# Kernel tuning notes

Measured on AMD Instinct MI355X. Metric: run time of the kernel, lower is better.

The kernel has to match this reference:

```python
"""Hybrid diffusion / flow-matching backbone: DEPTH layers of a parallel-branch trunk.

Each layer has two pre-RMSNorm, adaLN-modulated sub-layers with plain residual adds:
  1. token mixing: a single combined input projection feeds two parallel mixers that read the same
     normalised input.
     (A) short gated convolution: W_outA( B * conv3( C * x_in ) ), depthwise centred width-3 conv
         along latent grid rows.
     (B) bidirectional S5-style diagonal complex SSM: channels in groups of 16, each group drives one
         64-dim complex-diagonal state; ZOH discretisation; one associative scan per direction; the
         two directions are summed, then + D*u, GELU, and a GLU that maps to D_MODEL.
     The branches are merged by per-channel sigmoid gates taken from the same input projection.
     One output projection follows.
  2. dense SwiGLU FFN.
Context tokens are an un-noised prefix that uses the same weights and is modulated by c_ctx. They
read only context. Each latent SSM scan starts from the final context state of its own direction.
A final RMSNorm is applied.

Inputs:  x (BATCH, SEQ, D_MODEL), c (BATCH, D_MODEL), ctx (BATCH, CTX_LEN, D_MODEL), c_ctx (D_MODEL,)
         plus per-layer stacked parameters (leading DEPTH axis).
Output:  latent stream (BATCH, SEQ, D_MODEL).
"""
import jax, jax.numpy as jnp
from jax import lax
import numpy as np

D_MODEL = 1024
BATCH = 2
SEQ = 16384
DEPTH = 4

GRID_W = 64
CTX_LEN = 256
D_CONV = D_MODEL // 2
CONV_K = 3
D_SSM = D_MODEL // 2
SSM_GROUP = 16
N_GROUPS = D_SSM // SSM_GROUP
STATE = 64
N_DIR = 2
D_FF = -(-8 * D_MODEL // (3 * 256)) * 256
D_IN_PROJ = 3 * D_CONV + D_SSM + 2 * D_MODEL
SPLITS = [D_CONV, 2 * D_CONV, 3 * D_CONV, 3 * D_CONV + D_SSM, 3 * D_CONV + D_SSM + D_MODEL]
U_LO, U_HI = 3 * D_CONV, 3 * D_CONV + D_SSM
RMS_EPS = 1e-6
DT_MIN, DT_MAX = 1e-3, 1e-1


def rmsnorm(x, g):
    xf = x.astype(jnp.float32)
    y = xf * lax.rsqrt(jnp.mean(xf * xf, axis=-1, keepdims=True) + RMS_EPS)
    return (y * g.astype(jnp.float32)).astype(x.dtype)


def modulate(h, shift, scale):
    return h * (1 + scale) + shift


def conv_centered(z, w):
    pad = CONV_K // 2
    n = z.shape[-2]
    zp = jnp.pad(z, [(0, 0)] * (z.ndim - 2) + [(pad, pad), (0, 0)])
    return sum(lax.slice_in_dim(zp, k, k + n, axis=z.ndim - 2) * w[k] for k in range(CONV_K))


def zoh(lam_re, lam_im, log_dt, b_re, b_im):
    lam_re = lam_re.astype(jnp.float32)
    lam_im = lam_im.astype(jnp.float32)
    dt = jnp.exp(log_dt.astype(jnp.float32))[:, None]
    mag = jnp.exp(lam_re * dt)
    a_re = mag * jnp.cos(lam_im * dt)
    a_im = mag * jnp.sin(lam_im * dt)
    nr, ni = a_re - 1.0, a_im
    den = lam_re * lam_re + lam_im * lam_im
    f_re = (nr * lam_re + ni * lam_im) / den
    f_im = (ni * lam_re - nr * lam_im) / den
    br, bi = b_re.astype(jnp.float32), b_im.astype(jnp.float32)
    bb_re = f_re[..., None] * br - f_im[..., None] * bi
    bb_im = f_re[..., None] * bi + f_im[..., None] * br
    return a_re, a_im, bb_re, bb_im


def _linrec_combine(e1, e2):
    a1r, a1i, b1r, b1i = e1
    a2r, a2i, b2r, b2i = e2
    return (a2r * a1r - a2i * a1i,
            a2r * a1i + a2i * a1r,
            a2r * b1r - a2i * b1i + b2r,
            a2r * b1i + a2i * b1r + b2i)


def ssm_states(u, lam_re, lam_im, log_dt, b_re, b_im, h0):
    bsz, n = u.shape[0], u.shape[1]
    ug = u.astype(jnp.float32).reshape(bsz, n, N_GROUPS, SSM_GROUP)
    states = []
    for d in range(N_DIR):
        reverse = d == 1
        a_re, a_im, bb_re, bb_im = zoh(lam_re[d], lam_im[d], log_dt[d], b_re[d], b_im[d])
        bu_re = jnp.einsum('bngh,gph->bngp', ug, bb_re)
        bu_im = jnp.einsum('bngh,gph->bngp', ug, bb_im)
        if h0 is not None:
            hr, hi = h0[d]
            first = n - 1 if reverse else 0
            bu_re = bu_re.at[:, first].add(a_re * hr - a_im * hi)
            bu_im = bu_im.at[:, first].add(a_re * hi + a_im * hr)
        ar = jnp.broadcast_to(a_re, bu_re.shape)
        ai = jnp.broadcast_to(a_im, bu_re.shape)
        _, _, s_re, s_im = lax.associative_scan(
            _linrec_combine, (ar, ai, bu_re, bu_im), reverse=reverse, axis=1)
        states.append((s_re, s_im))
    return states


def final_states(states):
    (fr, fi), (br, bi) = states
    return [(fr[:, -1], fi[:, -1]), (br[:, 0], bi[:, 0])]


def ssm_readout(states, u, c_re, c_im, d_skip):
    bsz, n = u.shape[0], u.shape[1]
    y = u.astype(jnp.float32) * d_skip.astype(jnp.float32)
    for d, (s_re, s_im) in enumerate(states):
        yd = (jnp.einsum('bngp,ghp->bngh', s_re, c_re[d].astype(jnp.float32))
              - jnp.einsum('bngp,ghp->bngh', s_im, c_im[d].astype(jnp.float32)))
        y = y + yd.reshape(bsz, n, D_SSM)
    return y.astype(u.dtype)


def mixer(h, lp, rows, h0):
    z = h @ lp['w_in'] + lp['b_in']
    g_b, g_c, x_in, u, gate_a, gate_b = jnp.split(z, SPLITS, axis=-1)
    v = g_c * x_in
    if rows is None:
        v = conv_centered(v, lp['conv_w'])
    else:
        bsz, n, ch = v.shape
        v = conv_centered(v.reshape(bsz, rows, GRID_W, ch), lp['conv_w']).reshape(bsz, n, ch)
    y_a = (g_b * v) @ lp['w_out_a']
    states = ssm_states(u, lp['lam_re'], lp['lam_im'], lp['log_dt'], lp['b_re'], lp['b_im'], h0)
    s = jax.nn.gelu(ssm_readout(states, u, lp['c_re'], lp['c_im'], lp['d_skip']))
    glu_v, glu_g = jnp.split(s @ lp['w_glu'] + lp['b_glu'], 2, axis=-1)
    y_b = glu_v * jax.nn.sigmoid(glu_g)
    merged = jax.nn.sigmoid(gate_a) * y_a + jax.nn.sigmoid(gate_b) * y_b
    return merged @ lp['w_o'], states


def swiglu(h, w_in, w_out):
    g, u = jnp.split(h @ w_in, 2, axis=-1)
    return (jax.nn.silu(g) * u) @ w_out


def setup_inputs(seed: int = 0) -> dict:
    key = jax.random.key(seed)
    ks = jax.random.split(key, 32)
    f32 = jnp.float32
    nrm = lambda k, shape, s: jax.random.normal(k, shape, f32) * s
    n_idx = jnp.arange(STATE, dtype=f32)
    lam_re = -0.5 + nrm(ks[10], (DEPTH, N_DIR, N_GROUPS, STATE), 0.01)
    lam_im = jnp.pi * n_idx + nrm(ks[11], (DEPTH, N_DIR, N_GROUPS, STATE), 0.01)
    log_dt = jax.random.uniform(ks[12], (DEPTH, N_DIR, N_GROUPS), f32,
                                np.log(DT_MIN).astype(np.float32), np.log(DT_MAX).astype(np.float32))
    return {
        "x": nrm(ks[0], (BATCH, SEQ, D_MODEL), 1.0),
        "c": nrm(ks[1], (BATCH, D_MODEL), 1.0),
        "ctx": nrm(ks[2], (BATCH, CTX_LEN, D_MODEL), 1.0),
        "c_ctx": nrm(ks[3], (D_MODEL,), 1.0),
        "w_mod": nrm(ks[4], (DEPTH, D_MODEL, 6 * D_MODEL), 0.5 * D_MODEL ** -0.5),
        "b_mod": nrm(ks[5], (DEPTH, 6 * D_MODEL), 0.01),
        "norm1_g": 1.0 + nrm(ks[6], (DEPTH, D_MODEL), 0.02),
        "norm2_g": 1.0 + nrm(ks[7], (DEPTH, D_MODEL), 0.02),
        "w_in": nrm(ks[8], (DEPTH, D_MODEL, D_IN_PROJ), D_MODEL ** -0.5),
        "b_in": nrm(ks[9], (DEPTH, D_IN_PROJ), 0.01),
        "conv_w": nrm(ks[13], (DEPTH, CONV_K, D_CONV), CONV_K ** -0.5),
        "w_out_a": nrm(ks[14], (DEPTH, D_CONV, D_MODEL), D_CONV ** -0.5),
        "lam_re": lam_re,
        "lam_im": lam_im,
        "log_dt": log_dt,
        "b_re": nrm(ks[15], (DEPTH, N_DIR, N_GROUPS, STATE, SSM_GROUP), (2 * SSM_GROUP) ** -0.5),
        "b_im": nrm(ks[16], (DEPTH, N_DIR, N_GROUPS, STATE, SSM_GROUP), (2 * SSM_GROUP) ** -0.5),
        "c_re": nrm(ks[17], (DEPTH, N_DIR, N_GROUPS, SSM_GROUP, STATE), (2 * STATE) ** -0.5),
        "c_im": nrm(ks[18], (DEPTH, N_DIR, N_GROUPS, SSM_GROUP, STATE), (2 * STATE) ** -0.5),
        "d_skip": nrm(ks[19], (DEPTH, D_SSM), 1.0),
        "w_glu": nrm(ks[20], (DEPTH, D_SSM, 2 * D_MODEL), D_SSM ** -0.5),
        "b_glu": nrm(ks[21], (DEPTH, 2 * D_MODEL), 0.01),
        "w_o": nrm(ks[22], (DEPTH, D_MODEL, D_MODEL), D_MODEL ** -0.5),
        "w_ff_in": nrm(ks[23], (DEPTH, D_MODEL, 2 * D_FF), D_MODEL ** -0.5),
        "w_ff_out": nrm(ks[24], (DEPTH, D_FF, D_MODEL), D_FF ** -0.5),
        "final_g": 1.0 + nrm(ks[25], (D_MODEL,), 0.02),
    }


def reference(x, c, ctx, c_ctx, w_mod, b_mod, norm1_g, norm2_g, w_in, b_in, conv_w, w_out_a,
              lam_re, lam_im, log_dt, b_re, b_im, c_re, c_im, d_skip, w_glu, b_glu, w_o,
              w_ff_in, w_ff_out, final_g):
    rows = x.shape[1] // GRID_W
    silu_c = jax.nn.silu(c)
    silu_cc = jax.nn.silu(c_ctx)
    for l in range(DEPTH):
        last = l == DEPTH - 1
        lp = {'w_in': w_in[l], 'b_in': b_in[l], 'conv_w': conv_w[l], 'w_out_a': w_out_a[l],
              'lam_re': lam_re[l], 'lam_im': lam_im[l], 'log_dt': log_dt[l],
              'b_re': b_re[l], 'b_im': b_im[l], 'c_re': c_re[l], 'c_im': c_im[l],
              'd_skip': d_skip[l], 'w_glu': w_glu[l], 'b_glu': b_glu[l], 'w_o': w_o[l]}
        sh1, sc1, g1, sh2, sc2, g2 = [m[:, None, :] for m in
                                      jnp.split(silu_c @ w_mod[l] + b_mod[l], 6, axis=-1)]
        n_ctx_mod = 2 if last else 6
        modc = jnp.split(silu_cc @ w_mod[l][:, :n_ctx_mod * D_MODEL]
                         + b_mod[l][:n_ctx_mod * D_MODEL], n_ctx_mod, axis=-1)
        hc = modulate(rmsnorm(ctx, norm1_g[l]), modc[0], modc[1])
        if last:
            u_ctx = hc @ w_in[l][:, U_LO:U_HI] + b_in[l][U_LO:U_HI]
            ctx_states = ssm_states(u_ctx, lp['lam_re'], lp['lam_im'], lp['log_dt'],
                                    lp['b_re'], lp['b_im'], None)
        else:
            out_c, ctx_states = mixer(hc, lp, None, None)
        h0 = final_states(ctx_states)
        h = modulate(rmsnorm(x, norm1_g[l]), sh1, sc1)
        out, _ = mixer(h, lp, rows, h0)
        x = x + g1 * out
        x = x + g2 * swiglu(modulate(rmsnorm(x, norm2_g[l]), sh2, sc2), w_ff_in[l], w_ff_out[l])
        if not last:
            ctx = ctx + modc[2] * out_c
            ctx = ctx + modc[5] * swiglu(modulate(rmsnorm(ctx, norm2_g[l]), modc[3], modc[4]),
                                         w_ff_in[l], w_ff_out[l])
    return rmsnorm(x, final_g)
```

## Files before the change

### kernel.hip

```cpp
#include <hip/hip_runtime.h>
#include <hip/hip_cooperative_groups.h>
#include <cstdio>
#include <cstdint>
namespace cg = cooperative_groups;

#ifndef ONLY_SP
#define ONLY_SP -1
#endif
#ifndef MK_COOP
#define MK_COOP 1
#endif

#define LAS __attribute__((address_space(3)))
typedef unsigned short bf16_t;
typedef short bf16x8 __attribute__((ext_vector_type(8)));
typedef float f32x4 __attribute__((ext_vector_type(4)));
typedef unsigned u32x4 __attribute__((ext_vector_type(4)));

constexpr int D = 1024, SEQ = 16384, NLAT = 32768, CTXL = 256, NCTX = 512, TR = NLAT + NCTX  ;
constexpr int DEPTH = 4, DC = 512, DS = 512, NG = 32, NP = 64, DFF = 2816, DIN = 4096;
constexpr int NCH = TR / 64  , NCHP = 768, UROWS = NCHP * 64;
constexpr float RMS_EPS = 1e-6f;

constexpr size_t al(size_t x) { return (x + 4095) & ~(size_t)4095; }
constexpr size_t WS_ROWSS = 0;
constexpr size_t WS_MOD = al(WS_ROWSS + (size_t)TR * 16 * 4);
constexpr size_t WS_GSV = al(WS_MOD + (size_t)4 * 3 * 6144 * 4);
constexpr size_t WS_CIN = al(WS_GSV + (size_t)4 * 4 * 3 * 1024 * 4);
constexpr size_t WS_CFF = al(WS_CIN + (size_t)3 * 4096 * 4);
constexpr size_t WS_APOW = al(WS_CFF + (size_t)3 * 5632 * 4);
constexpr size_t WS_BBAR = al(WS_APOW + (size_t)4 * 2 * 32 * 65 * 64 * 2 * 4);
constexpr size_t WS_KC = al(WS_BBAR + (size_t)4 * 2 * 32 * 64 * 16 * 2 * 4);
constexpr size_t WS_WG = al(WS_KC + (size_t)32 * 127 * 256 * 2 + 8192);
constexpr size_t WS_MG = al(WS_WG + (size_t)32 * 256 * 1024 * 2);
constexpr size_t WS_SLOC = al(WS_MG + (size_t)32 * 1024 * 256 * 2);
constexpr size_t WS_SIN = al(WS_SLOC + (size_t)32 * NCHP * 256 * 4);
constexpr size_t WS_CTXX = al(WS_SIN + (size_t)32 * NCHP * 256 * 2);
constexpr size_t WS_WT = al(WS_CTXX + (size_t)NCTX * D * 4);
constexpr size_t WT_IN = 0, WT_OUTA = WT_IN + (size_t)DIN * D * 2, WT_GLU = WT_OUTA + (size_t)D * DC * 2, WT_O = WT_GLU + (size_t)2048 * DS * 2,
                 WT_FFIN = WT_O + (size_t)D * D * 2, WT_FFOUT = WT_FFIN + (size_t)2 * DFF * D * 2, WT_END = WT_FFOUT + (size_t)D * DFF * 2;
constexpr size_t WS_XS = al(WS_WT + WT_END);
constexpr size_t WS_YB = al(WS_XS + (size_t)TR * D * 2);
constexpr size_t WS_GB = al(WS_YB + (size_t)TR * D * 2);
constexpr size_t WS_V = al(WS_GB + (size_t)TR * DC * 2);
constexpr size_t WS_U = al(WS_V + (size_t)TR * DC * 2);
constexpr size_t WS_S = al(WS_U + (size_t)NG * UROWS * 16 * 2);
constexpr size_t WS_SGA = al(WS_S + (size_t)TR * DS * 2);
constexpr size_t WS_OVL_END = al(WS_SGA + (size_t)TR * D * 2);
constexpr size_t WS_HID = WS_GB;
static_assert(WS_HID + (size_t)TR * DFF * 2 <= WS_OVL_END, "hid overlay");
constexpr size_t WS_END = WS_OVL_END;
static_assert(WS_END <= (size_t)512 * 1024 * 1024, "workspace");

constexpr int LDS_BYTES = 147456;

__device__ __forceinline__ unsigned f2bf(float f) { unsigned u = __builtin_bit_cast(unsigned, f); return (u + 0x7fffu + ((u >> 16) & 1u)) >> 16; }
__device__ __forceinline__ unsigned pk2(float lo, float hi) { return f2bf(lo) | (f2bf(hi) << 16); }
__device__ __forceinline__ float bflo(unsigned w) { return __builtin_bit_cast(float, w << 16); }
__device__ __forceinline__ float bfhi(unsigned w) { return __builtin_bit_cast(float, w & 0xffff0000u); }
__device__ __forceinline__ float sigm(float x) { return __builtin_amdgcn_rcpf(1.0f + __expf(-x)); }
__device__ __forceinline__ float wave_sum(float v) {
#pragma unroll
    for (int o = 1; o < 64; o <<= 1) v += __shfl_xor(v, o);
    return v;
}
__device__ __forceinline__ void sincos_cw(float x, float& s, float& c) {
    const float q = rintf(x * 0.63661977236758134f);
    float r = fmaf(-q, 1.5703125f, x);
    r = fmaf(-q, 4.837512969970703125e-4f, r);
    r = fmaf(-q, 7.54978995489188e-8f, r);
    const float r2 = r * r;
    float sp = fmaf(r2, 2.7557319e-6f, -1.9841270e-4f); sp = fmaf(sp, r2, 8.3333333e-3f); sp = fmaf(sp, r2, -1.6666667e-1f); sp = fmaf(sp * r2, r, r);
    float cp = fmaf(r2, -2.7557319e-7f, 2.4801587e-5f); cp = fmaf(cp, r2, -1.3888889e-3f); cp = fmaf(cp, r2, 4.1666667e-2f); cp = fmaf(cp, r2, -0.5f); cp = fmaf(cp, r2, 1.0f);
    const int qi = (int)q & 3;
    const float ss = (qi & 1) ? cp : sp, cc = (qi & 1) ? sp : cp;
    s = (qi & 2) ? -ss : ss; c = ((qi + 1) & 2) ? -cc : cc;
}

namespace pg8 {
constexpr int BM = 256, BK = 64, HALF = 128, HTB = HALF * BK * 2, STAGE_BYTES = 8 * HTB, NXCD = 8, WGM = 8;
__host__ __device__ __forceinline__ int lds_byte(int r, int c) { const int st = (r >> 4) * 2 + (c >> 5), rr = r & 15, cc = c & 31, ob = rr * 64 + cc * 2; return st * 1024 + (ob ^ (((ob >> 9) & 1) << 5)); }
__host__ __device__ __forceinline__ void stage_rc(int b, int& R, int& C) { const int st = b / 1024, sb = b % 1024, swz = sb ^ (((sb >> 9) & 1) << 5); R = (st >> 1) * 16 + swz / 64; C = (st & 1) * 32 + (swz % 64) / 2; }
__host__ __device__ __forceinline__ int perm32(int rho) { const int n = rho >> 4, i = rho & 15; return 8 * (i >> 2) + 4 * n + (i & 3); }

struct Unit { int pm, pn, g; };
struct Seg { const char* A; const char* B; int tA, tB, gA, gB, hA, hB, kA, kB; };

struct Order {
    int nM, nN, nwg, G, c, grouped;
    __device__ void init(int nM_, int nN_, int nG_, int G_, int c_) { nM = nM_; nN = nN_; grouped = nG_ > 1; nwg = nM * nN * nG_; G = G_; c = c_; }
    __device__ bool next(int i, Unit& u) const {
        const long L = (long)i * G + c; if (L >= nwg) return false;
        if (grouped) { const int per = nM * nN; u.g = (int)L / per; const int r = (int)L % per; u.pm = r % nM; u.pn = r / nM; return true; }
        int wgid = (int)L; { const int q = nwg / NXCD, r = nwg % NXCD, xcd = wgid % NXCD, off = wgid / NXCD; wgid = (xcd < r ? xcd * (q + 1) : r * (q + 1) + (xcd - r) * q) + off; }
        const int nig = WGM * nN, gid = wgid / nig, fm = gid * WGM, gsz = (nM - fm) < WGM ? (nM - fm) : WGM;
        u.pm = fm + ((wgid % nig) % gsz); u.pn = (wgid % nig) / gsz; u.g = 0; return true;
    }
};

struct Voff { unsigned a0, a1, b0, b1; };
__device__ __forceinline__ Voff voff_plain(int tid, int ldaB, int ldbB) {
    Voff v; int R, C;
    stage_rc(tid * 16, R, C); { const int Rb = (R & ~31) + perm32(R & 31); v.a0 = (unsigned)(R * ldaB + C * 2); v.b0 = (unsigned)(Rb * ldbB + C * 2); }
    stage_rc(tid * 16 + 8192, R, C); { const int Rb = (R & ~31) + perm32(R & 31); v.a1 = (unsigned)(R * ldaB + C * 2); v.b1 = (unsigned)(Rb * ldbB + C * 2); }
    return v;
}

#define EPI_ARGS const f32x4 (&acc)[2][2][4][2], const pg8::Unit& u, int wr, int wc, int fr, int fq

template <class Epi, bool TWOSEG>
__device__ __forceinline__ void gemm_phase(LAS unsigned char* lds, const Seg s0, const Seg s1, const int nt0, const int nt_in, const Voff v0_in, const Voff v1_in, const Order& S, const Epi& E, const int tid) {
    int nt = nt_in; asm volatile("" : "+s"(nt));
    const int wid = __builtin_amdgcn_readfirstlane(tid >> 6), lane = tid & 63, wr = wid >> 2, wc = wid & 3, fr = lane & 15, fq = lane >> 4;
    const unsigned ldsw = (unsigned)wid * 1024u;
    const int aoff = lds_byte(wr * 64 + fr, fq * 8), boff = lds_byte(wc * 32 + fr, fq * 8);
#define PG8_SA(b, h) (((b) * 2 + (h)) * HTB)
#define PG8_SB(b, h) ((4 + (b) * 2 + (h)) * HTB)
#define PG8_SEG1(t) (TWOSEG && (t) >= nt0)
#define PG8_UA(u, t) (PG8_SEG1(t) ? (s1.A + (long long)((u).g * s1.gA + (u).pm * s1.tA + ((t) - nt0) * s1.kA)) : (s0.A + (long long)((u).g * s0.gA + (u).pm * s0.tA + (t) * s0.kA)))
#define PG8_UB(u, t) (PG8_SEG1(t) ? (s1.B + (long long)((u).g * s1.gB + (u).pn * s1.tB + ((t) - nt0) * s1.kB)) : (s0.B + (long long)((u).g * s0.gB + (u).pn * s0.tB + (t) * s0.kB)))
#define PG8_HA(t) (PG8_SEG1(t) ? s1.hA : s0.hA)
#define PG8_HB(t) (PG8_SEG1(t) ? s1.hB : s0.hB)
#define PG8_STG(bufoff, gptr, o0, o1) do { \
        __builtin_amdgcn_global_load_lds((const unsigned*)((gptr) + (o0)), (LAS unsigned*)(lds + (bufoff) + ldsw), 16, 0, 0); \
        __builtin_amdgcn_global_load_lds((const unsigned*)((gptr) + (o1)), (LAS unsigned*)(lds + (bufoff) + ldsw + 8192), 16, 0, 0); } while (0)
#define PG8_STG_A(bufoff, gptr, t) do { const bool s_ = PG8_SEG1(t); PG8_STG(bufoff, gptr, s_ ? v1.a0 : v0.a0, s_ ? v1.a1 : v0.a1); } while (0)
#define PG8_STG_B(bufoff, gptr, t) do { const bool s_ = PG8_SEG1(t); PG8_STG(bufoff, gptr, s_ ? v1.b0 : v0.b0, s_ ? v1.b1 : v0.b1); } while (0)
#define PG8_LDA(dst, b, h) do { _Pragma("unroll") for (int m = 0; m < 4; ++m) _Pragma("unroll") for (int k = 0; k < 2; ++k) dst[m][k] = *(const LAS bf16x8*)(lds + PG8_SA(b, h) + aoff + m * 2048 + k * 1024); } while (0)
#define PG8_LDB(dst, b, h) do { _Pragma("unroll") for (int n = 0; n < 2; ++n) _Pragma("unroll") for (int k = 0; k < 2; ++k) dst[n][k] = *(const LAS bf16x8*)(lds + PG8_SB(b, h) + boff + n * 2048 + k * 1024); } while (0)
#define PG8_MMA(ai, bj, At, Bt) do { __builtin_amdgcn_s_setprio(1); _Pragma("unroll") for (int m = 0; m < 4; ++m) _Pragma("unroll") for (int n = 0; n < 2; ++n) _Pragma("unroll") for (int k = 0; k < 2; ++k) \
        acc[ai][bj][m][n] = __builtin_amdgcn_mfma_f32_16x16x32_bf16(Bt[n][k], At[m][k], acc[ai][bj][m][n], 0, 0, 0); __builtin_amdgcn_s_setprio(0); } while (0)
#define PG8_WAIT_V(n) asm volatile("s_waitcnt vmcnt(" #n ")" ::: "memory")
#define PG8_WAIT_L(n) asm volatile("s_waitcnt lgkmcnt(" #n ")" ::: "memory")
#define PG8_BAR __builtin_amdgcn_s_barrier()
#define PG8_SCHED __builtin_amdgcn_sched_barrier(0)
    Unit cur, nxt; int ui = 0;
    if (!S.next(0, cur)) return;
    f32x4 acc[2][2][4][2];
#pragma unroll
    for (int a = 0; a < 2; ++a)
#pragma unroll
        for (int b = 0; b < 2; ++b)
#pragma unroll
            for (int m = 0; m < 4; ++m)
#pragma unroll
                for (int n = 0; n < 2; ++n) acc[a][b][m][n] = (f32x4){0.f, 0.f, 0.f, 0.f};
    bf16x8 At[4][2], B0[2][2], B1[2][2];
    Voff v0 = v0_in, v1 = v1_in;
    asm volatile("" : "+v"(v0.a0), "+v"(v0.a1), "+v"(v0.b0), "+v"(v0.b1));
    if (TWOSEG) asm volatile("" : "+v"(v1.a0), "+v"(v1.a1), "+v"(v1.b0), "+v"(v1.b1));
    {
        const char* cA0 = PG8_UA(cur, 0); const char* cB0 = PG8_UB(cur, 0); const char* cA1 = PG8_UA(cur, 1); const char* cB1 = PG8_UB(cur, 1);
        PG8_STG_B(PG8_SB(0, 0), cB0, 0); PG8_STG_A(PG8_SA(0, 0), cA0, 0); PG8_STG_B(PG8_SB(0, 1), cB0 + PG8_HB(0), 0); PG8_STG_A(PG8_SA(0, 1), cA0 + PG8_HA(0), 0);
        if (wr == 1) PG8_BAR;
        PG8_WAIT_V(4); PG8_BAR;
        PG8_STG_B(PG8_SB(1, 0), cB1, 1); PG8_STG_A(PG8_SA(1, 0), cA1, 1); PG8_STG_B(PG8_SB(1, 1), cB1 + PG8_HB(1), 1);
        PG8_WAIT_V(6); PG8_BAR;
    }
    for (;;) {
        const bool has_next = S.next(ui + 1, nxt);
        Unit nu; nu.pm = has_next ? nxt.pm : cur.pm; nu.pn = has_next ? nxt.pn : cur.pn; nu.g = has_next ? nxt.g : cur.g;
#pragma clang loop unroll(disable)
        for (int t = 0; t < nt; t += 2) {
            const bool last = (t == nt - 2);
            const int t1 = t + 1, t2 = last ? 0 : t + 2, t3 = t2 + 1;
            Unit u2; u2.pm = last ? nu.pm : cur.pm; u2.pn = last ? nu.pn : cur.pn; u2.g = last ? nu.g : cur.g;
            const char* a1 = PG8_UA(cur, t1);
            const char* a2 = PG8_UA(u2, t2); const char* b2 = PG8_UB(u2, t2);
            const char* a3 = PG8_UA(u2, t3); const char* b3 = PG8_UB(u2, t3);
            PG8_LDB(B0, 0, 0); PG8_SCHED; PG8_LDA(At, 0, 0); PG8_STG_A(PG8_SA(1, 1), a1 + PG8_HA(t1), t1);
            PG8_WAIT_L(8); PG8_BAR; PG8_WAIT_L(0); PG8_MMA(0, 0, At, B0); PG8_BAR; PG8_SCHED;
            PG8_LDB(B1, 0, 1); PG8_STG_B(PG8_SB(0, 0), b2, t2);
            PG8_BAR; PG8_WAIT_L(0); PG8_MMA(0, 1, At, B1); PG8_BAR;
            PG8_LDA(At, 0, 1); PG8_STG_A(PG8_SA(0, 0), a2, t2);
            PG8_BAR; PG8_WAIT_L(0); PG8_MMA(1, 0, At, B0); PG8_BAR; PG8_SCHED;
            PG8_STG_B(PG8_SB(0, 1), b2 + PG8_HB(t2), t2);
            PG8_WAIT_V(6); PG8_BAR; PG8_MMA(1, 1, At, B1); PG8_BAR;
            PG8_LDB(B0, 1, 0); PG8_SCHED; PG8_LDA(At, 1, 0); PG8_STG_A(PG8_SA(0, 1), a2 + PG8_HA(t2), t2);
            PG8_WAIT_L(8); PG8_BAR; PG8_WAIT_L(0); PG8_MMA(0, 0, At, B0); PG8_BAR; PG8_SCHED;
            PG8_LDB(B1, 1, 1); PG8_STG_B(PG8_SB(1, 0), b3, t3);
            PG8_BAR; PG8_WAIT_L(0); PG8_MMA(0, 1, At, B1); PG8_BAR;
            PG8_LDA(At, 1, 1); PG8_STG_A(PG8_SA(1, 0), a3, t3);
            PG8_BAR; PG8_WAIT_L(0); PG8_MMA(1, 0, At, B0); PG8_BAR; PG8_SCHED;
            PG8_STG_B(PG8_SB(1, 1), b3 + PG8_HB(t3), t3);
            PG8_WAIT_V(6); PG8_BAR; PG8_MMA(1, 1, At, B1); PG8_BAR;
        }
        E(acc, cur, wr, wc, fr, fq);
        if (!has_next) break;
#pragma unroll
        for (int a = 0; a < 2; ++a)
#pragma unroll
            for (int b = 0; b < 2; ++b)
#pragma unroll
                for (int m = 0; m < 4; ++m)
#pragma unroll
                    for (int n = 0; n < 2; ++n) acc[a][b][m][n] = (f32x4){0.f, 0.f, 0.f, 0.f};
        cur = nxt; ++ui;
    }
    PG8_WAIT_V(0);
    if (wr == 0) PG8_BAR;
    PG8_BAR;
#undef PG8_SA
#undef PG8_SB
#undef PG8_SEG1
#undef PG8_UA
#undef PG8_UB
#undef PG8_HA
#undef PG8_HB
#undef PG8_STG
#undef PG8_STG_A
#undef PG8_STG_B
#undef PG8_LDA
#undef PG8_LDB
#undef PG8_MMA
#undef PG8_WAIT_V
#undef PG8_WAIT_L
#undef PG8_BAR
#undef PG8_SCHED
}
}

struct Args { const float* in[26]; float* out; unsigned char* ws; int ph_lo, ph_hi, coop, pad; };

struct Ctx {
    const float* const* in; float* out; unsigned char* ws; LAS unsigned char* lds;
    int tid, lane, wave, G, bid;
};
#define WSP(T, off) ((T*)(C.ws + (off)))
__device__ __forceinline__ int sid_of_pm(int pm) { return pm < 64 ? 0 : (pm < 128 ? 1 : 2); }
__device__ __forceinline__ int sid_of_row(int r) { return r < SEQ ? 0 : (r < NLAT ? 1 : 2); }

struct F8 { f32x4 lo, hi; };
__device__ __forceinline__ F8 ld8(const float* p) { F8 r; r.lo = *(const f32x4*)p; r.hi = *(const f32x4*)(p + 4); return r; }
__device__ __forceinline__ void st8bf(bf16_t* p, const float (&v)[8]) { u32x4 w; w.x = pk2(v[0], v[1]); w.y = pk2(v[2], v[3]); w.z = pk2(v[4], v[5]); w.w = pk2(v[6], v[7]); *(u32x4*)p = w; }
__device__ __forceinline__ void ld8bf(const bf16_t* p, float (&v)[8]) { const u32x4 w = *(const u32x4*)p; v[0] = bflo(w.x); v[1] = bfhi(w.x); v[2] = bflo(w.y); v[3] = bfhi(w.y); v[4] = bflo(w.z); v[5] = bfhi(w.z); v[6] = bflo(w.w); v[7] = bfhi(w.w); }
#define ACC8(dst, ai, bj, m) do { _Pragma("unroll") for (int j_ = 0; j_ < 4; ++j_) { dst[j_] = acc[ai][bj][m][0][j_]; dst[4 + j_] = acc[ai][bj][m][1][j_]; } } while (0)
#define F8ARR(dst, f) do { _Pragma("unroll") for (int j_ = 0; j_ < 4; ++j_) { dst[j_] = (f).lo[j_]; dst[4 + j_] = (f).hi[j_]; } } while (0)
__device__ __forceinline__ float rstd_of(const float* rowss, int row) {
    const f32x4* p = (const f32x4*)(rowss + (size_t)row * 16); const f32x4 a = p[0], b = p[1], c = p[2], d = p[3];
    const float s = ((a[0] + a[1]) + (a[2] + a[3])) + ((b[0] + b[1]) + (b[2] + b[3])) + ((c[0] + c[1]) + (c[2] + c[3])) + ((d[0] + d[1]) + (d[2] + d[3]));
    return rsqrtf(s * (1.0f / 1024.0f) + RMS_EPS);
}

struct EpiIn {
    const float* rowss; const float* cin; bf16_t *gb, *v, *uu, *sga, *sgb;
    __device__ __forceinline__ void operator()(EPI_ARGS) const {
        const int sid = sid_of_pm(u.pm), lc = wc * 32 + 8 * fq, pn = u.pn;
        float c0[8], c1[8];
        { const F8 a = ld8(cin + sid * DIN + pn * 256 + lc), b = ld8(cin + sid * DIN + pn * 256 + 128 + lc); F8ARR(c0, a); F8ARR(c1, b); }
#pragma unroll
        for (int ai = 0; ai < 2; ++ai)
#pragma unroll
            for (int m = 0; m < 4; ++m) {
                const int row = u.pm * 256 + ai * 128 + wr * 64 + m * 16 + fr;
                const float rs = rstd_of(rowss, row);
                float z0[8], z1[8]; ACC8(z0, ai, 0, m); ACC8(z1, ai, 1, m);
#pragma unroll
                for (int j = 0; j < 8; ++j) { z0[j] = fmaf(rs, z0[j], c0[j]); z1[j] = fmaf(rs, z1[j], c1[j]); }
                if (pn < 2) { st8bf(gb + (size_t)row * DC + pn * 256 + lc, z0); st8bf(gb + (size_t)row * DC + pn * 256 + 128 + lc, z1); }
                else if (pn < 6) {
#pragma unroll
                    for (int j = 0; j < 8; ++j) z0[j] *= z1[j];
                    st8bf(v + (size_t)row * DC + (pn - 2) * 128 + lc, z0); }
                else if (pn < 8) {
                    const int col0 = (pn - 6) * 256 + lc, col1 = col0 + 128;
                    st8bf(uu + ((size_t)(col0 >> 4) * UROWS + row) * 16 + (col0 & 8), z0);
                    st8bf(uu + ((size_t)(col1 >> 4) * UROWS + row) * 16 + (col1 & 8), z1); }
                else {
#pragma unroll
                    for (int j = 0; j < 8; ++j) { z0[j] = sigm(z0[j]); z1[j] = sigm(z1[j]); }
                    bf16_t* dst = (pn < 12) ? (sga + (size_t)row * D + (pn - 8) * 256 + lc) : (sgb + (size_t)row * D + (pn - 12) * 256 + lc);
                    st8bf(dst, z0); st8bf(dst + 128, z1); }
                asm volatile("" ::: "memory");
            }
    }
};
struct EpiSloc {
    float* sloc;
    __device__ __forceinline__ void operator()(EPI_ARGS) const {
        const int lc = wc * 32 + 8 * fq;
#pragma unroll
        for (int ai = 0; ai < 2; ++ai)
#pragma unroll
            for (int m = 0; m < 4; ++m) {
                const int ch = u.pm * 256 + ai * 128 + wr * 64 + m * 16 + fr;
                if (ch < NCH) {
                    float* dst = sloc + ((size_t)u.g * NCHP + ch) * 256 + lc;
                    *(f32x4*)(dst) = acc[ai][0][m][0]; *(f32x4*)(dst + 4) = acc[ai][0][m][1];
                    *(f32x4*)(dst + 128) = acc[ai][1][m][0]; *(f32x4*)(dst + 132) = acc[ai][1][m][1]; }
                asm volatile("" ::: "memory");
            }
    }
};
struct EpiSsm {
    const bf16_t* uu; const float* dskip; bf16_t* s;
    __device__ __forceinline__ void operator()(EPI_ARGS) const {
        const int lc = wc * 32 + 8 * fq;
#pragma unroll
        for (int bj = 0; bj < 2; ++bj) {
            const int n = u.pn * 256 + bj * 128 + lc, t = n >> 4, hh = n & 8;
            float dk[8]; { const F8 a = ld8(dskip + u.g * 16 + hh); F8ARR(dk, a); }
#pragma unroll
            for (int ai = 0; ai < 2; ++ai)
#pragma unroll
                for (int m = 0; m < 4; ++m) {
                    const int ch = u.pm * 256 + ai * 128 + wr * 64 + m * 16 + fr;
                    if (ch < NCH) {
                        const int tok = ch * 64 + t;
                        float y[8], uv[8]; ACC8(y, ai, bj, m); ld8bf(uu + ((size_t)u.g * UROWS + tok) * 16 + hh, uv);
#pragma unroll
                        for (int j = 0; j < 8; ++j) { const float x = fmaf(dk[j], uv[j], y[j]); y[j] = x * sigm(1.5957691216f * (x + 0.044715f * x * x * x)); }
                        st8bf(s + (size_t)tok * DS + u.g * 16 + hh, y); }
                    asm volatile("" ::: "memory");
                }
        }
    }
};
struct EpiGlu {
    const float* bglu; bf16_t* yb;
    __device__ __forceinline__ void operator()(EPI_ARGS) const {
        const int lc = wc * 32 + 8 * fq, col = u.pn * 128 + lc;
        float bv[8], bg[8]; { const F8 a = ld8(bglu + col), b = ld8(bglu + 1024 + col); F8ARR(bv, a); F8ARR(bg, b); }
#pragma unroll
        for (int ai = 0; ai < 2; ++ai)
#pragma unroll
            for (int m = 0; m < 4; ++m) {
                const int row = u.pm * 256 + ai * 128 + wr * 64 + m * 16 + fr;
                float vv[8], gg[8], sg[8]; ACC8(vv, ai, 0, m); ACC8(gg, ai, 1, m);
                bf16_t* p = yb + (size_t)row * D + col; ld8bf(p, sg);
#pragma unroll
                for (int j = 0; j < 8; ++j) vv[j] = sg[j] * (vv[j] + bv[j]) * sigm(gg[j] + bg[j]);
                st8bf(p, vv);
                asm volatile("" ::: "memory");
            }
    }
};
struct EpiMerge {
    const bf16_t* sga; bf16_t* yb;
    __device__ __forceinline__ void operator()(EPI_ARGS) const {
        const int lc = wc * 32 + 8 * fq;
#pragma unroll
        for (int ai = 0; ai < 2; ++ai)
#pragma unroll
            for (int m = 0; m < 4; ++m) {
                const int row = u.pm * 256 + ai * 128 + wr * 64 + m * 16 + fr;
#pragma unroll
                for (int bj = 0; bj < 2; ++bj) {
                    const size_t o = (size_t)row * D + u.pn * 256 + bj * 128 + lc;
                    float ya[8], a[8], b[8]; ACC8(ya, ai, bj, m); ld8bf(sga + o, a); ld8bf(yb + o, b);
#pragma unroll
                    for (int j = 0; j < 8; ++j) ya[j] = fmaf(a[j], ya[j], b[j]);
                    st8bf(yb + o, ya); }
                asm volatile("" ::: "memory");
            }
    }
};
struct EpiRes {
    float* xlat; float* xctx; const float* gate; const float* gsn; bf16_t* xs; float* rowss; int emit;
    __device__ __forceinline__ void operator()(EPI_ARGS) const {
        const int sid = sid_of_pm(u.pm), lc = wc * 32 + 8 * fq;
        float ss[2][4];
#pragma unroll
        for (int ai = 0; ai < 2; ++ai)
#pragma unroll
            for (int m = 0; m < 4; ++m) ss[ai][m] = 0.f;
#pragma unroll
        for (int bj = 0; bj < 2; ++bj) {
            const int col = u.pn * 256 + bj * 128 + lc;
            float gt[8], gs[8]; { const F8 a = ld8(gate + sid * D + col); F8ARR(gt, a); }
            if (emit) { const F8 b = ld8(gsn + sid * D + col); F8ARR(gs, b); } else {
#pragma unroll
                for (int j = 0; j < 8; ++j) gs[j] = 0.f; }
#pragma unroll
            for (int ai = 0; ai < 2; ++ai)
#pragma unroll
                for (int m = 0; m < 4; ++m) {
                    const int row = u.pm * 256 + ai * 128 + wr * 64 + m * 16 + fr;
                    float* xp = (row < NLAT ? xlat + (size_t)row * D : xctx + (size_t)(row - NLAT) * D) + col;
                    float y[8], x[8]; ACC8(y, ai, bj, m); { const F8 a = ld8(xp); F8ARR(x, a); }
                    float q = 0.f;
#pragma unroll
                    for (int j = 0; j < 8; ++j) { x[j] = fmaf(gt[j], y[j], x[j]); q = fmaf(x[j], x[j], q); }
                    *(f32x4*)xp = (f32x4){x[0], x[1], x[2], x[3]}; *(f32x4*)(xp + 4) = (f32x4){x[4], x[5], x[6], x[7]};
                    if (emit) {
#pragma unroll
                        for (int j = 0; j < 8; ++j) x[j] *= gs[j];
                        st8bf(xs + (size_t)row * D + col, x); }
                    ss[ai][m] += q;
                    asm volatile("" ::: "memory");
                }
        }
        if (emit) {
#pragma unroll
            for (int ai = 0; ai < 2; ++ai)
#pragma unroll
                for (int m = 0; m < 4; ++m) {
                    float q = ss[ai][m]; q += __shfl_xor(q, 16); q += __shfl_xor(q, 32);
                    const int row = u.pm * 256 + ai * 128 + wr * 64 + m * 16 + fr;
                    if (fq == 0) rowss[(size_t)row * 16 + u.pn * 4 + wc] = q; }
        }
    }
};
struct EpiFf {
    const float* rowss; const float* cff; bf16_t* hid;
    __device__ __forceinline__ void operator()(EPI_ARGS) const {
        const int sid = sid_of_pm(u.pm), lc = wc * 32 + 8 * fq;
        float c0[8], c1[8];
        { const F8 a = ld8(cff + sid * 2 * DFF + u.pn * 256 + lc), b = ld8(cff + sid * 2 * DFF + u.pn * 256 + 128 + lc); F8ARR(c0, a); F8ARR(c1, b); }
#pragma unroll
        for (int ai = 0; ai < 2; ++ai)
#pragma unroll
            for (int m = 0; m < 4; ++m) {
                const int row = u.pm * 256 + ai * 128 + wr * 64 + m * 16 + fr;
                const float rs = rstd_of(rowss, row);
                float g[8], uu[8]; ACC8(g, ai, 0, m); ACC8(uu, ai, 1, m);
#pragma unroll
                for (int j = 0; j < 8; ++j) { const float gg = fmaf(rs, g[j], c0[j]), uv = fmaf(rs, uu[j], c1[j]); g[j] = gg * sigm(gg) * uv; }
                st8bf(hid + (size_t)row * DFF + u.pn * 128 + lc, g);
                asm volatile("" ::: "memory");
            }
    }
};

template <int MAP  >
__device__ __forceinline__ int colmap(int v) {
    if (MAP == 1) { if (v >= 512 && v < 1536) { const int q = (v - 512) >> 8, r = (v - 512) & 255; return r < 128 ? 512 + 128 * q + r : 1024 + 128 * q + (r - 128); } return v; }
    if (MAP == 2) { const int q = v >> 8, r = v & 255; return r < 128 ? 128 * q + r : DFF + 128 * q + (r - 128); }
    return v;
}
template <int MAP, bool SILU>
__device__ __forceinline__ void gemv3_item(Ctx& C, int item, const float* W, int ldw, const float* v0, const float* v1, const float* v2, const float* bias, float* out, int ostride) {
    LAS float* red = (LAS float*)C.lds;
    const int vcol = item * 64 + C.lane, oc = colmap<MAP>(vcol);
    float a0 = 0.f, a1 = 0.f, a2 = 0.f;
    const int k0 = C.wave * 128;
#pragma unroll 8
    for (int k = k0; k < k0 + 128; ++k) {
        const float w = W[(size_t)k * ldw + oc];
        float x0 = v0[k], x1 = v1[k], x2 = v2[k];
        if (SILU) { x0 *= sigm(x0); x1 *= sigm(x1); x2 *= sigm(x2); }
        a0 = fmaf(x0, w, a0); a1 = fmaf(x1, w, a1); a2 = fmaf(x2, w, a2);
    }
    red[(C.wave * 3 + 0) * 64 + C.lane] = a0; red[(C.wave * 3 + 1) * 64 + C.lane] = a1; red[(C.wave * 3 + 2) * 64 + C.lane] = a2;
    __syncthreads();
    if (C.tid < 192) {
        const int s = C.tid >> 6, l = C.tid & 63; float r = 0.f;
#pragma unroll
        for (int w = 0; w < 8; ++w) r += red[(w * 3 + s) * 64 + l];
        const int vc = item * 64 + l, o2 = colmap<MAP>(vc);
        out[(size_t)s * ostride + vc] = r + (bias ? bias[o2] : 0.f);
    }
    __syncthreads();
}

template <int MAP  >
__device__ __forceinline__ int vrow_of(int n) {
    if (MAP == 1) { if (n >= 512 && n < 1024) { const int q = (n - 512) >> 7, r = (n - 512) & 127; return 512 + 256 * q + r; }
                    if (n >= 1024 && n < 1536) { const int q = (n - 1024) >> 7, r = (n - 1024) & 127; return 512 + 256 * q + 128 + r; } return n; }
    if (MAP == 2) { return n < 1024 ? 256 * (n >> 7) + (n & 127) : 256 * ((n - 1024) >> 7) + 128 + ((n - 1024) & 127); }
    if (MAP == 3) { return n < DFF ? 256 * (n >> 7) + (n & 127) : 256 * ((n - DFF) >> 7) + 128 + ((n - DFF) & 127); }
    return n;
}
template <int MAP>
__device__ __forceinline__ void transpose_item(const float* W, int K, int N, bf16_t* WT, LAS float* scr, int item, int lane) {
    const int nblk = N / 32, kb = item / nblk, nb = item % nblk, k0 = 64 * kb, n0 = 32 * nb;
#pragma unroll 8
    for (int i = 0; i < 32; ++i) { const int kk = 2 * i + (lane >> 5); scr[kk * 33 + (lane & 31)] = W[(size_t)(k0 + kk) * N + n0 + (lane & 31)]; }
    asm volatile("s_waitcnt lgkmcnt(0)" ::: "memory");
    const int c = lane & 7;
#pragma unroll
    for (int j = 0; j < 4; ++j) { const int n = (lane >> 3) + 8 * j; const LAS float* s = scr + (8 * c) * 33 + n;
        u32x4 o; o.x = pk2(s[0 * 33], s[1 * 33]); o.y = pk2(s[2 * 33], s[3 * 33]); o.z = pk2(s[4 * 33], s[5 * 33]); o.w = pk2(s[6 * 33], s[7 * 33]);
        *(u32x4*)(WT + (size_t)vrow_of<MAP>(n0 + n) * K + k0 + 8 * c) = o; }
    asm volatile("s_waitcnt lgkmcnt(0)" ::: "memory");
}

__device__ __forceinline__ void phase_p0(Ctx& C) {
    float* mod = WSP(float, WS_MOD);
    const float* c0 = C.in[1]; const float* c1 = C.in[1] + D; const float* cc = C.in[3];
    for (int it = C.bid; it < DEPTH * 96; it += C.G) {
        const int l = it / 96, item = it % 96;
        gemv3_item<0, true>(C, item, C.in[4] + (size_t)l * D * 6144, 6144, c0, c1, cc, C.in[5] + (size_t)l * 6144, mod + (size_t)l * 3 * 6144, 6144);
    }
    float* apow = WSP(float, WS_APOW); float* bbar = WSP(float, WS_BBAR);
    const int gt = C.bid * 512 + C.tid, GT = C.G * 512;
    for (int i = gt; i < DEPTH * 2 * NG * 65 * NP; i += GT) {
        const int p = i & 63, e = (i >> 6) % 65, ldg = (i >> 6) / 65;
        const float dt = expf(C.in[14][ldg]);
        const float lr = C.in[12][ldg * 64 + p], li = C.in[13][ldg * 64 + p];
        const float mag = expf((float)e * lr * dt); float s, c; sincos_cw((float)e * (li * dt), s, c);
        apow[(size_t)i * 2] = mag * c; apow[(size_t)i * 2 + 1] = mag * s;
    }
    for (int i = gt; i < DEPTH * 2 * NG * NP; i += GT) {
        const int ldg = i >> 6;
        const float dt = expf(C.in[14][ldg]);
        const float lr = C.in[12][i], li = C.in[13][i];
        const float mag = expf(lr * dt); float s, c; sincos_cw(li * dt, s, c);
        const float ar = mag * c, ai = mag * s, nr = ar - 1.0f, ni = ai, den = lr * lr + li * li;
        const float fr = (nr * lr + ni * li) / den, fi = (ni * lr - nr * li) / den;
        const float* br = C.in[15] + (size_t)i * 16; const float* bi = C.in[16] + (size_t)i * 16;
#pragma unroll
        for (int h = 0; h < 16; ++h) { const float x = br[h], y = bi[h]; bbar[((size_t)i * 16 + h) * 2] = fr * x - fi * y; bbar[((size_t)i * 16 + h) * 2 + 1] = fr * y + fi * x; }
    }
}

__device__ __forceinline__ void phase_prep(Ctx& C, int l) {
    const float* mod = WSP(float, WS_MOD) + (size_t)l * 3 * 6144;
    {
        LAS float* scr = (LAS float*)(C.lds + 8192 + C.wave * 8448);
        unsigned char* wt = C.ws + WS_WT;
        const int gw = C.bid * 8 + C.wave, NGW = C.G * 8;
        constexpr int I0 = 16 * 128, I1 = 8 * 32, I2 = 8 * 64, I3 = 16 * 32, I4 = 16 * 176, I5 = 44 * 32;
        for (int it = gw; it < I0 + I1 + I2 + I3 + I4 + I5; it += NGW) {
            int r = it;
            if (r < I0) { transpose_item<1>(C.in[8] + (size_t)l * D * DIN, D, DIN, (bf16_t*)(wt + WT_IN), scr, r, C.lane); continue; } r -= I0;
            if (r < I1) { transpose_item<0>(C.in[11] + (size_t)l * DC * D, DC, D, (bf16_t*)(wt + WT_OUTA), scr, r, C.lane); continue; } r -= I1;
            if (r < I2) { transpose_item<2>(C.in[20] + (size_t)l * DS * 2048, DS, 2048, (bf16_t*)(wt + WT_GLU), scr, r, C.lane); continue; } r -= I2;
            if (r < I3) { transpose_item<0>(C.in[22] + (size_t)l * D * D, D, D, (bf16_t*)(wt + WT_O), scr, r, C.lane); continue; } r -= I3;
            if (r < I4) { transpose_item<3>(C.in[23] + (size_t)l * D * 2 * DFF, D, 2 * DFF, (bf16_t*)(wt + WT_FFIN), scr, r, C.lane); continue; } r -= I4;
            transpose_item<0>(C.in[24] + (size_t)l * DFF * D, DFF, D, (bf16_t*)(wt + WT_FFOUT), scr, r, C.lane);
        }
        __syncthreads();
    }
    for (int it = C.bid; it < 64 + 88; it += C.G) {
        if (it < 64) gemv3_item<1, false>(C, it, C.in[8] + (size_t)l * D * DIN, DIN, mod + 0, mod + 6144, mod + 2 * 6144, C.in[9] + (size_t)l * DIN, WSP(float, WS_CIN), DIN);
        else gemv3_item<2, false>(C, it - 64, C.in[23] + (size_t)l * D * 2 * DFF, 2 * DFF, mod + 3072, mod + 6144 + 3072, mod + 2 * 6144 + 3072, nullptr, WSP(float, WS_CFF), 2 * DFF);
    }
    const int gt = C.bid * 512 + C.tid, GT = C.G * 512;
    if (l == 0) {
        float* gsv = WSP(float, WS_GSV); const float* modall = WSP(float, WS_MOD);
        for (int i = gt; i < DEPTH * 4 * 3 * D; i += GT) {
            const int k = i & 1023, sid = (i >> 10) % 3, w = ((i >> 10) / 3) & 3, ll = (i >> 10) / 12;
            const float* mv = modall + ((size_t)ll * 3 + sid) * 6144;
            float r;
            if (w == 0) r = C.in[6][ll * D + k] * (1.0f + mv[1024 + k]);
            else if (w == 1) r = C.in[7][ll * D + k] * (1.0f + mv[4096 + k]);
            else if (w == 2) r = mv[2048 + k];
            else r = mv[5120 + k];
            gsv[i] = r;
        }
    }
    const float* apow = WSP(float, WS_APOW) + (size_t)l * 2 * NG * 65 * NP * 2;
    const float* bbar = WSP(float, WS_BBAR) + (size_t)l * 2 * NG * NP * 16 * 2;
    const float* cre = C.in[17] + (size_t)l * 2 * NG * 16 * NP; const float* cim = C.in[18] + (size_t)l * 2 * NG * 16 * NP;
    {
        bf16_t* kc = WSP(bf16_t, WS_KC);
        for (int it2 = C.bid; it2 < (NG * 127 + 1) / 2; it2 += C.G) {
            const int it = it2 * 2 + (C.tid >> 8);
            if (it < NG * 127) {
                const int g = it / 127, dd = it % 127, d = dd - 63, ho = (C.tid >> 4) & 15, hi = C.tid & 15;
                float val = 0.f;
#pragma unroll
                for (int dir = 0; dir < 2; ++dir) {
                    if ((dir == 0 && d >= 0) || (dir == 1 && d <= 0)) {
                        const int e = d < 0 ? -d : d;
                        const float* ap = apow + ((size_t)(dir * NG + g) * 65 + e) * NP * 2;
                        const float* bb = bbar + (size_t)(dir * NG + g) * NP * 32 + hi * 2;
                        const float* cr = cre + ((size_t)(dir * NG + g) * 16 + ho) * NP; const float* ci = cim + ((size_t)(dir * NG + g) * 16 + ho) * NP;
                        for (int p = 0; p < NP; ++p) {
                            const float pr = ap[p * 2], pi = ap[p * 2 + 1], br = bb[p * 32], bi = bb[p * 32 + 1];
                            const float er = pr * br - pi * bi, ei = pr * bi + pi * br;
                            val += cr[p] * er - ci[p] * ei;
                        }
                    }
                }
                kc[(size_t)it * 256 + ho * 16 + hi] = (bf16_t)f2bf(val);
            }
        }
    }
    {
        bf16_t* wg = WSP(bf16_t, WS_WG);
        for (int i = gt; i < NG * 256 * 64; i += GT) {
            const int j = i & 63, n = (i >> 6) & 255, g = i >> 14, dir = n >> 7, ri = (n >> 6) & 1, p = n & 63, e = dir ? j : 63 - j;
            const float* ap = apow + (((size_t)(dir * NG + g) * 65 + e) * NP + p) * 2; const float pr = ap[0], pi = ap[1];
            const float* bb = bbar + ((size_t)(dir * NG + g) * NP + p) * 32;
            float o[16];
#pragma unroll
            for (int h = 0; h < 16; ++h) { const float br = bb[h * 2], bi = bb[h * 2 + 1]; o[h] = ri ? (pr * bi + pi * br) : (pr * br - pi * bi); }
            u32x4 w0, w1; w0.x = pk2(o[0], o[1]); w0.y = pk2(o[2], o[3]); w0.z = pk2(o[4], o[5]); w0.w = pk2(o[6], o[7]);
            w1.x = pk2(o[8], o[9]); w1.y = pk2(o[10], o[11]); w1.z = pk2(o[12], o[13]); w1.w = pk2(o[14], o[15]);
            u32x4* dst = (u32x4*)(wg + ((size_t)g * 256 + n) * 1024 + j * 16); dst[0] = w0; dst[1] = w1;
        }
    }
    {
        bf16_t* mg = WSP(bf16_t, WS_MG);
        for (int i = gt; i < NG * 1024 * 32; i += GT) {
            const int kc8 = i & 31, n = (i >> 5) & 1023, g = i >> 15, t = n >> 4, ho = n & 15, k0 = kc8 * 8, dir = k0 >> 7, ri = (k0 >> 6) & 1, p0 = k0 & 63, e = dir ? 64 - t : t + 1;
            const float* ap = apow + (((size_t)(dir * NG + g) * 65 + e) * NP + p0) * 2;
            const float* cr = cre + ((size_t)(dir * NG + g) * 16 + ho) * NP + p0; const float* ci = cim + ((size_t)(dir * NG + g) * 16 + ho) * NP + p0;
            float o[8];
#pragma unroll
            for (int q = 0; q < 8; ++q) { const float pr = ap[q * 2], pi = ap[q * 2 + 1]; o[q] = ri ? -(cr[q] * pi + ci[q] * pr) : (cr[q] * pr - ci[q] * pi); }
            st8bf(mg + ((size_t)g * 1024 + n) * 256 + k0, o);
        }
    }
    if (l == 0) {
        const float* modall = WSP(float, WS_MOD);
        const int gw = C.bid * 8 + C.wave, NGW = C.G * 8;
        for (int row = gw; row < TR; row += NGW) {
            const int sid = sid_of_row(row);
            const float* src = row < NLAT ? C.in[0] + (size_t)row * D : C.in[2] + (size_t)(row - NLAT) * D;
            float* dst = row < NLAT ? C.out + (size_t)row * D : WSP(float, WS_CTXX) + (size_t)(row - NLAT) * D;
            bf16_t* xs = WSP(bf16_t, WS_XS) + (size_t)row * D;
            float q = 0.f;
#pragma unroll
            for (int j = 0; j < 4; ++j) {
                const int k = j * 256 + C.lane * 4;
                const f32x4 x = *(const f32x4*)(src + k), ng = *(const f32x4*)(C.in[6] + k), sc = *(const f32x4*)(modall + (size_t)sid * 6144 + 1024 + k);
                *(f32x4*)(dst + k) = x; q += (x[0] * x[0] + x[1] * x[1]) + (x[2] * x[2] + x[3] * x[3]);
                const unsigned w0 = pk2(x[0] * ng[0] * (1.f + sc[0]), x[1] * ng[1] * (1.f + sc[1])), w1 = pk2(x[2] * ng[2] * (1.f + sc[2]), x[3] * ng[3] * (1.f + sc[3]));
                *(unsigned long long*)(xs + k) = (unsigned long long)w0 | ((unsigned long long)w1 << 32);
            }
            q = wave_sum(q);
            if (C.lane < 16) WSP(float, WS_ROWSS)[(size_t)row * 16 + C.lane] = C.lane == 0 ? q : 0.f;
        }
    }
}

__device__ __forceinline__ void phase_conv(Ctx& C, int l) {
    const float* cw = C.in[10] + (size_t)l * 3 * DC;
    bf16_t* gb = WSP(bf16_t, WS_GB); const bf16_t* v = WSP(bf16_t, WS_V);
    const int gt = C.bid * 512 + C.tid, GT = C.G * 512;
    for (int i = gt; i < TR * 64; i += GT) {
        const int row = i >> 6, c8 = (i & 63) * 8;
        const bool lat = row < NLAT; const int pos = lat ? (row & 63) : ((row - NLAT) & 255), lastp = lat ? 63 : 255;
        float a[8], b[8], c[8], g[8], w0[8], w1[8], w2[8];
        ld8bf(v + (size_t)row * DC + c8, b);
        if (pos > 0) ld8bf(v + (size_t)(row - 1) * DC + c8, a); else {
#pragma unroll
            for (int j = 0; j < 8; ++j) a[j] = 0.f; }
        if (pos < lastp) ld8bf(v + (size_t)(row + 1) * DC + c8, c); else {
#pragma unroll
            for (int j = 0; j < 8; ++j) c[j] = 0.f; }
        ld8bf(gb + (size_t)row * DC + c8, g);
        { const F8 x = ld8(cw + c8), y = ld8(cw + DC + c8), z = ld8(cw + 2 * DC + c8); F8ARR(w0, x); F8ARR(w1, y); F8ARR(w2, z); }
#pragma unroll
        for (int j = 0; j < 8; ++j) g[j] *= (w0[j] * a[j] + w1[j] * b[j] + w2[j] * c[j]);
        st8bf(gb + (size_t)row * DC + c8, g);
    }
}

__device__ __forceinline__ void phase_scan(Ctx& C, int l) {
    const int i = C.bid * 512 + C.tid;
    if (i >= 2 * 2 * NG * NP) return;
    const int p = i & 63, g = (i >> 6) & 31, dir = (i >> 11) & 1, b = i >> 12;
    const float* ap = WSP(float, WS_APOW) + ((((size_t)(l * 2 + dir) * NG + g) * 65 + 64) * NP + p) * 2;
    const float ar = ap[0], ai = ap[1];
    const float* sl = WSP(float, WS_SLOC) + (size_t)g * NCHP * 256 + dir * 128 + p;
    bf16_t* so = WSP(bf16_t, WS_SIN) + (size_t)g * NCHP * 256 + dir * 128 + p;
    float sr = 0.f, si = 0.f;
    for (int st = 0; st < 260; ++st) {
        int ch;
        if (dir == 0) ch = st < 4 ? 512 + 4 * b + st : 256 * b + (st - 4);
        else ch = st < 4 ? 512 + 4 * b + 3 - st : 256 * b + 255 - (st - 4);
        so[(size_t)ch * 256] = (bf16_t)f2bf(sr); so[(size_t)ch * 256 + 64] = (bf16_t)f2bf(si);
        const float lr = sl[(size_t)ch * 256], li = sl[(size_t)ch * 256 + 64];
        const float nr = ar * sr - ai * si + lr, ni = ar * si + ai * sr + li;
        sr = nr; si = ni;
    }
}

__device__ __forceinline__ void phase_final(Ctx& C) {
    const int gw = C.bid * 8 + C.wave, NGW = C.G * 8;
    const float* fg = C.in[25];
    for (int row = gw; row < NLAT; row += NGW) {
        float* xr = C.out + (size_t)row * D; f32x4 x[4]; float q = 0.f;
#pragma unroll
        for (int j = 0; j < 4; ++j) { x[j] = *(const f32x4*)(xr + j * 256 + C.lane * 4); q += (x[j][0] * x[j][0] + x[j][1] * x[j][1]) + (x[j][2] * x[j][2] + x[j][3] * x[j][3]); }
        q = wave_sum(q); const float rs = rsqrtf(q * (1.0f / 1024.0f) + RMS_EPS);
#pragma unroll
        for (int j = 0; j < 4; ++j) { const f32x4 g = *(const f32x4*)(fg + j * 256 + C.lane * 4); *(f32x4*)(xr + j * 256 + C.lane * 4) = x[j] * rs * g; }
    }
}

template <class Epi>
__device__ __forceinline__ void gemm_plain(Ctx& C, const bf16_t* A, const bf16_t* Bt, int M, int N, int K, const Epi& E) {
    pg8::Seg s; s.A = (const char*)A; s.B = (const char*)Bt; s.tA = 256 * K * 2; s.tB = 256 * K * 2; s.gA = 0; s.gB = 0; s.hA = 128 * K * 2; s.hB = 128 * K * 2; s.kA = 128; s.kB = 128;
    const pg8::Voff v = pg8::voff_plain(C.tid, K * 2, K * 2);
    pg8::Order S; S.init(M / 256, N / 256, 1, C.G, C.bid);
    pg8::gemm_phase<Epi, false>(C.lds, s, s, K / 64, K / 64, v, v, S, E, C.tid);
}

constexpr int PH_PER_LAYER = 10, N_PHASES = 1 + DEPTH * PH_PER_LAYER + 1;

__global__ void __launch_bounds__(512, 2) mega(Args args) {
    extern __shared__ __attribute__((aligned(16))) unsigned char lds_raw[];
    Ctx C;
    C.in = args.in; C.out = args.out; C.ws = args.ws; C.lds = (LAS unsigned char*)lds_raw;
    C.G = gridDim.x; C.bid = blockIdx.x;

    for (int ph = args.ph_lo; ph < args.ph_hi; ++ph) {
        { int t_ = threadIdx.x; asm volatile("" : "+v"(t_)); C.tid = t_; C.lane = t_ & 63; C.wave = __builtin_amdgcn_readfirstlane(t_ >> 6); }
        if (ph == 0) phase_p0(C);
        else if (ph == N_PHASES - 1) phase_final(C);
        else {
            const int l = (ph - 1) / PH_PER_LAYER, sp = (ph - 1) % PH_PER_LAYER;
            unsigned char* wt = C.ws + WS_WT;
            switch ((ONLY_SP >= 0) ? ONLY_SP : sp) {
            case 0: phase_prep(C, l); break;
            case 1: {
                EpiIn E{WSP(float, WS_ROWSS), WSP(float, WS_CIN), WSP(bf16_t, WS_GB), WSP(bf16_t, WS_V), WSP(bf16_t, WS_U), WSP(bf16_t, WS_SGA), WSP(bf16_t, WS_YB)};
                gemm_plain(C, WSP(bf16_t, WS_XS), (const bf16_t*)(wt + WT_IN), TR, DIN, D, E);
            } break;
            case 2: {
                pg8::Seg s; s.A = (const char*)WSP(bf16_t, WS_U); s.B = (const char*)WSP(bf16_t, WS_WG);
                s.tA = 256 * 1024 * 2; s.gA = UROWS * 16 * 2; s.hA = 128 * 1024 * 2; s.kA = 128;
                s.tB = 0; s.gB = 256 * 1024 * 2; s.hB = 128 * 1024 * 2; s.kB = 128;
                const pg8::Voff v = pg8::voff_plain(C.tid, 2048, 2048);
                pg8::Order S; S.init(3, 1, NG, C.G, C.bid);
                EpiSloc E{WSP(float, WS_SLOC)};
                pg8::gemm_phase<EpiSloc, false>(C.lds, s, s, 16, 16, v, v, S, E, C.tid);
                phase_conv(C, l);
            } break;
            case 3: phase_scan(C, l); break;
            case 4: {
                pg8::Seg s0, s1;
                s0.A = (const char*)WSP(bf16_t, WS_U); s0.tA = 256 * 1024 * 2; s0.gA = UROWS * 16 * 2; s0.hA = 128 * 1024 * 2; s0.kA = 128;
                s0.B = (const char*)WSP(bf16_t, WS_KC) + 2 * 63 * 256 - 1536; s0.tB = 8192; s0.gB = 127 * 256 * 2; s0.hB = 4096; s0.kB = -2048;
                s1.A = (const char*)WSP(bf16_t, WS_SIN); s1.tA = 256 * 256 * 2; s1.gA = NCHP * 256 * 2; s1.hA = 128 * 256 * 2; s1.kA = 128;
                s1.B = (const char*)WSP(bf16_t, WS_MG); s1.tB = 256 * 256 * 2; s1.gB = 1024 * 256 * 2; s1.hB = 128 * 256 * 2; s1.kB = 128;
                pg8::Voff v0 = pg8::voff_plain(C.tid, 2048, 32), v1 = pg8::voff_plain(C.tid, 512, 512);
                {
                    int R, Cc; pg8::stage_rc(C.tid * 16, R, Cc); int Rb = (R & ~31) + pg8::perm32(R & 31);
                    v0.b0 = (unsigned)(Rb * 32 - (Cc >> 4) * 512 + (Cc & 15) * 2 + 1536);
                    pg8::stage_rc(C.tid * 16 + 8192, R, Cc); Rb = (R & ~31) + pg8::perm32(R & 31);
                    v0.b1 = (unsigned)(Rb * 32 - (Cc >> 4) * 512 + (Cc & 15) * 2 + 1536);
                }
                pg8::Order S; S.init(3, 4, NG, C.G, C.bid);
                EpiSsm E{WSP(bf16_t, WS_U), C.in[19] + (size_t)l * DS, WSP(bf16_t, WS_S)};
                pg8::gemm_phase<EpiSsm, true>(C.lds, s0, s1, 16, 20, v0, v1, S, E, C.tid);
            } break;
            case 5: {
                EpiGlu E{C.in[21] + (size_t)l * 2048, WSP(bf16_t, WS_YB)};
                gemm_plain(C, WSP(bf16_t, WS_S), (const bf16_t*)(wt + WT_GLU), TR, 2048, DS, E);
            } break;
            case 6: {
                EpiMerge E{WSP(bf16_t, WS_SGA), WSP(bf16_t, WS_YB)};
                gemm_plain(C, WSP(bf16_t, WS_GB), (const bf16_t*)(wt + WT_OUTA), TR, D, DC, E);
            } break;
            case 7: {
                const float* gsv = WSP(float, WS_GSV) + (size_t)l * 4 * 3 * D;
                EpiRes E{C.out, WSP(float, WS_CTXX), gsv + 2 * 3 * D, gsv + 1 * 3 * D, WSP(bf16_t, WS_XS), WSP(float, WS_ROWSS), 1};
                gemm_plain(C, WSP(bf16_t, WS_YB), (const bf16_t*)(wt + WT_O), TR, D, D, E);
            } break;
            case 8: {
                EpiFf E{WSP(float, WS_ROWSS), WSP(float, WS_CFF), WSP(bf16_t, WS_HID)};
                gemm_plain(C, WSP(bf16_t, WS_XS), (const bf16_t*)(wt + WT_FFIN), TR, 2 * DFF, D, E);
            } break;
            case 9: {
                const int ln = l + 1 < DEPTH ? l + 1 : l;
                const float* gsv = WSP(float, WS_GSV);
                EpiRes E{C.out, WSP(float, WS_CTXX), gsv + ((size_t)l * 4 + 3) * 3 * D, gsv + ((size_t)ln * 4 + 0) * 3 * D, WSP(bf16_t, WS_XS), WSP(float, WS_ROWSS), l + 1 < DEPTH ? 1 : 0};
                gemm_plain(C, WSP(bf16_t, WS_HID), (const bf16_t*)(wt + WT_FFOUT), TR, D, DFF, E);
            } break;
            }
        }
        if (ph + 1 < args.ph_hi) {
            if (args.coop) cg::this_grid().sync();
        }
    }
}

extern "C" void kernel_launch(void* const* d_in, const int* in_sizes, int n_in, void* d_out, int out_size, void* d_ws, size_t ws_size, hipStream_t stream) {
    static int grid = 0;
    if (grid == 0) {
        if (n_in != 26 || out_size != NLAT * D || ws_size < WS_END) { fprintf(stderr, "kernel_launch: unexpected shapes (n_in %d out %d ws %zu need %zu)\n", n_in, out_size, ws_size, (size_t)WS_END); grid = -1; return; }
        if (hipFuncSetAttribute((const void*)mega, hipFuncAttributeMaxDynamicSharedMemorySize, LDS_BYTES) != hipSuccess) { fprintf(stderr, "hipFuncSetAttribute failed\n"); grid = -1; return; }
        int dev = 0, cus = 0, per_cu = 0;
        hipGetDevice(&dev); hipDeviceGetAttribute(&cus, hipDeviceAttributeMultiprocessorCount, dev);
        hipOccupancyMaxActiveBlocksPerMultiprocessor(&per_cu, (const void*)mega, 512, LDS_BYTES);
        (void)hipGetLastError();
        if (per_cu < 1) fprintf(stderr, "occupancy query says %d blocks per CU\n", per_cu);
        grid = cus > 0 ? cus : 256;
    }
    if (grid < 0) return;
    Args a{};
    for (int i = 0; i < 26; ++i) a.in[i] = (const float*)d_in[i];
    a.out = (float*)d_out; a.ws = (unsigned char*)d_ws; a.pad = 0;
#if MK_COOP
    a.ph_lo = 0; a.ph_hi = N_PHASES; a.coop = 1;
    void* kargs[] = {&a};
    hipError_t e = hipLaunchCooperativeKernel((const void*)mega, dim3(grid), dim3(512), kargs, LDS_BYTES, stream);
    if (e != hipSuccess) fprintf(stderr, "cooperative launch failed: %s (grid %d)\n", hipGetErrorString(e), grid);
#else
    for (int ph = 0; ph < N_PHASES; ++ph) {
        a.ph_lo = ph; a.ph_hi = ph + 1; a.coop = 0;
        hipLaunchKernelGGL(mega, dim3(grid), dim3(512), LDS_BYTES, stream, a);
    }
#endif
}
```

Baseline: 8.270 ms.

## Add hierarchical XCD grid barrier, split prep phase, trim last-layer GEMM rows

Measured after the change: 6.780 ms. 1.22x faster.

```diff
diff --git a/kernel.hip b/kernel.hip
--- a/kernel.hip
+++ b/kernel.hip
@@ -4,9 +4,19 @@
 #include <cstdint>
 namespace cg = cooperative_groups;
 
+#ifndef PROBE_EMPTY
+#define PROBE_EMPTY 0
+#endif
+#ifndef EPI_FENCE
+#define EPI_FENCE
+#endif
 #ifndef ONLY_SP
 #define ONLY_SP -1
 #endif
+#ifndef PROBE_SP
+#define PROBE_SP -2
+#endif
+#define PROBE_REP 4
 #ifndef MK_COOP
 #define MK_COOP 1
 #endif
@@ -23,7 +33,8 @@
 constexpr float RMS_EPS = 1e-6f;
 
 constexpr size_t al(size_t x) { return (x + 4095) & ~(size_t)4095; }
-constexpr size_t WS_ROWSS = 0;
+constexpr size_t WS_BAR = 0;
+constexpr size_t WS_ROWSS = 16384;
 constexpr size_t WS_MOD = al(WS_ROWSS + (size_t)TR * 16 * 4);
 constexpr size_t WS_GSV = al(WS_MOD + (size_t)4 * 3 * 6144 * 4);
 constexpr size_t WS_CIN = al(WS_GSV + (size_t)4 * 4 * 3 * 1024 * 4);
@@ -75,6 +86,68 @@
     const int qi = (int)q & 3;
     const float ss = (qi & 1) ? cp : sp, cc = (qi & 1) ? sp : cp;
     s = (qi & 2) ? -ss : ss; c = ((qi + 1) & 2) ? -cc : cc;
+}
+
+
+#define XB_TMO      128
+#define XB_XCNT(j)  (256  + 64 * (j))
+#define XB_XSUB(j)  (1280 + 64 * (j))
+#define XB_XGEN(j)  (2304 + 64 * (j))
+#define XB_TOP      3328
+#define XB_TOPGEN   3392
+#define XCD_BAR_WORDS 3456
+#define XB_SPIN_CAP (1u << 18)
+__device__ __forceinline__ unsigned xb_ld(unsigned* p)              { return __hip_atomic_load(p, __ATOMIC_RELAXED, __HIP_MEMORY_SCOPE_AGENT); }
+__device__ __forceinline__ unsigned xb_add(unsigned* p, unsigned v) { return __hip_atomic_fetch_add(p, v, __ATOMIC_RELAXED, __HIP_MEMORY_SCOPE_AGENT); }
+__device__ __forceinline__ unsigned xb_xcc_id() { return (unsigned)__builtin_amdgcn_s_getreg((3 << 11) | 20) & 0xFu; }
+#define XB_SPIN(cond, bar) do { unsigned _sp = 0; while (cond) { __builtin_amdgcn_s_sleep(1); \
+    if ((++_sp & 255u) == 0u) { if (xb_ld(&(bar)[XB_TMO])) break; if (_sp > XB_SPIN_CAP) { atomicAdd(&(bar)[XB_TMO], 1u); break; } } } } while (0)
+struct XcdBarrier { unsigned* bar; unsigned x; volatile LAS unsigned* st; };
+__device__ __forceinline__ XcdBarrier xcd_barrier_post(unsigned* bar, volatile LAS unsigned* st, int tid) {
+    XcdBarrier b; b.bar = bar; b.x = xb_xcc_id(); b.st = st;
+    if (tid == 0) (void)xb_add(&bar[XB_XCNT(b.x)], 1u);
+    return b;
+}
+__device__ __forceinline__ void xcd_barrier_complete(unsigned* bar, unsigned x, unsigned& nloc, unsigned& nx) {
+    const unsigned G = gridDim.x * gridDim.y * gridDim.z;
+    unsigned sum, cnt, mine, sp = 0u;
+    for (;;) {
+        sum = 0u; cnt = 0u; mine = 0u;
+#pragma unroll
+        for (unsigned j = 0; j < 16; ++j) { const unsigned c = xb_ld(&bar[XB_XCNT(j)]); sum += c; cnt += (c > 0u) ? 1u : 0u; mine = (j == x) ? c : mine; }
+        if (sum == G) break;
+        __builtin_amdgcn_s_sleep(1);
+        if ((++sp & 255u) == 0u) { if (xb_ld(&bar[XB_TMO])) break; if (sp > XB_SPIN_CAP) { atomicAdd(&bar[XB_TMO], 1u); break; } }
+    }
+    nloc = mine > 0u ? mine : 1u; nx = cnt > 0u ? cnt : 1u;
+}
+__device__ __forceinline__ void xcd_barrier(const XcdBarrier& b, int tid) {
+    asm volatile("s_waitcnt vmcnt(0)" ::: "memory");
+    __syncthreads();
+    if (tid == 0) {
+        unsigned* bar = b.bar;
+        __builtin_amdgcn_s_waitcnt(0);
+        unsigned nloc = b.st[0], nx = b.st[1];
+        if (nloc == 0u) { xcd_barrier_complete(bar, b.x, nloc, nx); b.st[0] = nloc; b.st[1] = nx; }
+        const unsigned old = xb_add(&bar[XB_XSUB(b.x)], 1u);
+        const unsigned gen = old / nloc;
+        if (old + 1u == (gen + 1u) * nloc) {
+            __builtin_amdgcn_fence(__ATOMIC_RELEASE, "agent");
+            asm volatile("s_waitcnt vmcnt(0)" ::: "memory");
+            const unsigned og = xb_add(&bar[XB_TOP], 1u);
+            const unsigned tg = og / nx;
+            if (og + 1u == (tg + 1u) * nx) xb_add(&bar[XB_TOPGEN], 1u);
+            else XB_SPIN(xb_ld(&bar[XB_TOPGEN]) == tg, bar);
+            __builtin_amdgcn_fence(__ATOMIC_ACQUIRE, "agent");
+            xb_add(&bar[XB_XGEN(b.x)], 1u);
+            asm volatile("s_waitcnt vmcnt(0)" ::: "memory");
+        } else {
+            XB_SPIN(xb_ld(&bar[XB_XGEN(b.x)]) == gen, bar);
+            __builtin_amdgcn_fence(__ATOMIC_ACQUIRE, "agent");
+            asm volatile("s_waitcnt vmcnt(0)" ::: "memory");
+        }
+    }
+    __syncthreads();
 }
 
 namespace pg8 {
@@ -271,7 +344,7 @@
                     for (int j = 0; j < 8; ++j) { z0[j] = sigm(z0[j]); z1[j] = sigm(z1[j]); }
                     bf16_t* dst = (pn < 12) ? (sga + (size_t)row * D + (pn - 8) * 256 + lc) : (sgb + (size_t)row * D + (pn - 12) * 256 + lc);
                     st8bf(dst, z0); st8bf(dst + 128, z1); }
-                asm volatile("" ::: "memory");
+                EPI_FENCE;
             }
     }
 };
@@ -288,7 +361,7 @@
                     float* dst = sloc + ((size_t)u.g * NCHP + ch) * 256 + lc;
                     *(f32x4*)(dst) = acc[ai][0][m][0]; *(f32x4*)(dst + 4) = acc[ai][0][m][1];
                     *(f32x4*)(dst + 128) = acc[ai][1][m][0]; *(f32x4*)(dst + 132) = acc[ai][1][m][1]; }
-                asm volatile("" ::: "memory");
+                EPI_FENCE;
             }
     }
 };
@@ -311,7 +384,7 @@
 #pragma unroll
                         for (int j = 0; j < 8; ++j) { const float x = fmaf(dk[j], uv[j], y[j]); y[j] = x * sigm(1.5957691216f * (x + 0.044715f * x * x * x)); }
                         st8bf(s + (size_t)tok * DS + u.g * 16 + hh, y); }
-                    asm volatile("" ::: "memory");
+                    EPI_FENCE;
                 }
         }
     }
@@ -331,7 +404,7 @@
 #pragma unroll
                 for (int j = 0; j < 8; ++j) vv[j] = sg[j] * (vv[j] + bv[j]) * sigm(gg[j] + bg[j]);
                 st8bf(p, vv);
-                asm volatile("" ::: "memory");
+                EPI_FENCE;
             }
     }
 };
@@ -351,7 +424,7 @@
 #pragma unroll
                     for (int j = 0; j < 8; ++j) ya[j] = fmaf(a[j], ya[j], b[j]);
                     st8bf(yb + o, ya); }
-                asm volatile("" ::: "memory");
+                EPI_FENCE;
             }
     }
 };
@@ -387,7 +460,7 @@
                         for (int j = 0; j < 8; ++j) x[j] *= gs[j];
                         st8bf(xs + (size_t)row * D + col, x); }
                     ss[ai][m] += q;
-                    asm volatile("" ::: "memory");
+                    EPI_FENCE;
                 }
         }
         if (emit) {
@@ -401,6 +474,17 @@
         }
     }
 };
+struct EpiNone { float* sink; __device__ __forceinline__ void operator()(EPI_ARGS) const {
+    float t = 0.f;
+#pragma unroll
+    for (int ai = 0; ai < 2; ++ai)
+#pragma unroll
+        for (int bj = 0; bj < 2; ++bj)
+#pragma unroll
+            for (int m = 0; m < 4; ++m)
+#pragma unroll
+                for (int n = 0; n < 2; ++n) t += (acc[ai][bj][m][n][0] + acc[ai][bj][m][n][1]) + (acc[ai][bj][m][n][2] + acc[ai][bj][m][n][3]);
+    if (t == 1.2345678e33f) sink[u.pm + wr + wc + fr + fq] = t; } };
 struct EpiFf {
     const float* rowss; const float* cff; bf16_t* hid;
     __device__ __forceinline__ void operator()(EPI_ARGS) const {
@@ -417,7 +501,7 @@
 #pragma unroll
                 for (int j = 0; j < 8; ++j) { const float gg = fmaf(rs, g[j], c0[j]), uv = fmaf(rs, uu[j], c1[j]); g[j] = gg * sigm(gg) * uv; }
                 st8bf(hid + (size_t)row * DFF + u.pn * 128 + lc, g);
-                asm volatile("" ::: "memory");
+                EPI_FENCE;
             }
     }
 };
@@ -428,18 +512,18 @@
     if (MAP == 2) { const int q = v >> 8, r = v & 255; return r < 128 ? 128 * q + r : DFF + 128 * q + (r - 128); }
     return v;
 }
-template <int MAP, bool SILU>
-__device__ __forceinline__ void gemv3_item(Ctx& C, int item, const float* W, int ldw, const float* v0, const float* v1, const float* v2, const float* bias, float* out, int ostride) {
-    LAS float* red = (LAS float*)C.lds;
+template <int MAP>
+__device__ __forceinline__ void gemv3_item(Ctx& C, int item, const float* W, int ldw, const LAS float* vecs, LAS float* red, const float* bias, float* out, int ostride) {
     const int vcol = item * 64 + C.lane, oc = colmap<MAP>(vcol);
     float a0 = 0.f, a1 = 0.f, a2 = 0.f;
     const int k0 = C.wave * 128;
-#pragma unroll 8
-    for (int k = k0; k < k0 + 128; ++k) {
-        const float w = W[(size_t)k * ldw + oc];
-        float x0 = v0[k], x1 = v1[k], x2 = v2[k];
-        if (SILU) { x0 *= sigm(x0); x1 *= sigm(x1); x2 *= sigm(x2); }
-        a0 = fmaf(x0, w, a0); a1 = fmaf(x1, w, a1); a2 = fmaf(x2, w, a2);
+#pragma unroll 1
+    for (int kb = 0; kb < 4; ++kb) {
+        float w[32];
+#pragma unroll
+        for (int i = 0; i < 32; ++i) w[i] = W[(size_t)(k0 + kb * 32 + i) * ldw + oc];
+#pragma unroll
+        for (int i = 0; i < 32; ++i) { const int k = k0 + kb * 32 + i; a0 = fmaf(vecs[k], w[i], a0); a1 = fmaf(vecs[1024 + k], w[i], a1); a2 = fmaf(vecs[2048 + k], w[i], a2); }
     }
     red[(C.wave * 3 + 0) * 64 + C.lane] = a0; red[(C.wave * 3 + 1) * 64 + C.lane] = a1; red[(C.wave * 3 + 2) * 64 + C.lane] = a2;
     __syncthreads();
@@ -477,10 +561,14 @@
 
 __device__ __forceinline__ void phase_p0(Ctx& C) {
     float* mod = WSP(float, WS_MOD);
-    const float* c0 = C.in[1]; const float* c1 = C.in[1] + D; const float* cc = C.in[3];
-    for (int it = C.bid; it < DEPTH * 96; it += C.G) {
-        const int l = it / 96, item = it % 96;
-        gemv3_item<0, true>(C, item, C.in[4] + (size_t)l * D * 6144, 6144, c0, c1, cc, C.in[5] + (size_t)l * 6144, mod + (size_t)l * 3 * 6144, 6144);
+    {
+        LAS float* vecs = (LAS float*)C.lds; LAS float* red = vecs + 3072;
+        for (int i = C.tid; i < 3072; i += 512) { const float x = i < 2048 ? C.in[1][i] : C.in[3][i - 2048]; vecs[i] = x * sigm(x); }
+        __syncthreads();
+        for (int it = C.bid; it < DEPTH * 96; it += C.G) {
+            const int l = it / 96, item = it % 96;
+            gemv3_item<0>(C, item, C.in[4] + (size_t)l * D * 6144, 6144, vecs, red, C.in[5] + (size_t)l * 6144, mod + (size_t)l * 3 * 6144, 6144);
+        }
     }
     float* apow = WSP(float, WS_APOW); float* bbar = WSP(float, WS_BBAR);
     const int gt = C.bid * 512 + C.tid, GT = C.G * 512;
@@ -504,9 +592,12 @@
     }
 }
 
-__device__ __forceinline__ void phase_prep(Ctx& C, int l) {
-    const float* mod = WSP(float, WS_MOD) + (size_t)l * 3 * 6144;
-    {
+#ifndef PREP_PART
+#define PREP_PART 15
+#endif
+__device__ __forceinline__ void phase_prep(Ctx& C, int l, int rep) {
+    const int parts = rep ? PREP_PART : 15;
+    if (parts & 1) {
         LAS float* scr = (LAS float*)(C.lds + 8192 + C.wave * 8448);
         unsigned char* wt = C.ws + WS_WT;
         const int gw = C.bid * 8 + C.wave, NGW = C.G * 8;
@@ -522,10 +613,6 @@
         }
         __syncthreads();
     }
-    for (int it = C.bid; it < 64 + 88; it += C.G) {
-        if (it < 64) gemv3_item<1, false>(C, it, C.in[8] + (size_t)l * D * DIN, DIN, mod + 0, mod + 6144, mod + 2 * 6144, C.in[9] + (size_t)l * DIN, WSP(float, WS_CIN), DIN);
-        else gemv3_item<2, false>(C, it - 64, C.in[23] + (size_t)l * D * 2 * DFF, 2 * DFF, mod + 3072, mod + 6144 + 3072, mod + 2 * 6144 + 3072, nullptr, WSP(float, WS_CFF), 2 * DFF);
-    }
     const int gt = C.bid * 512 + C.tid, GT = C.G * 512;
     if (l == 0) {
         float* gsv = WSP(float, WS_GSV); const float* modall = WSP(float, WS_MOD);
@@ -543,32 +630,42 @@
     const float* apow = WSP(float, WS_APOW) + (size_t)l * 2 * NG * 65 * NP * 2;
     const float* bbar = WSP(float, WS_BBAR) + (size_t)l * 2 * NG * NP * 16 * 2;
     const float* cre = C.in[17] + (size_t)l * 2 * NG * 16 * NP; const float* cim = C.in[18] + (size_t)l * 2 * NG * 16 * NP;
-    {
+    if (parts & 4) {
         bf16_t* kc = WSP(bf16_t, WS_KC);
-        for (int it2 = C.bid; it2 < (NG * 127 + 1) / 2; it2 += C.G) {
-            const int it = it2 * 2 + (C.tid >> 8);
-            if (it < NG * 127) {
-                const int g = it / 127, dd = it % 127, d = dd - 63, ho = (C.tid >> 4) & 15, hi = C.tid & 15;
+        LAS float* Es = (LAS float*)C.lds;
+        LAS float* Cs = Es + 2 * 4 * 16 * 132;
+        for (int it = C.bid; it < NG * 16; it += C.G) {
+            const int g = it >> 4, eg = it & 15;
+#pragma unroll 4
+            for (int i = 0; i < 16; ++i) {
+                const int idx = C.tid + 512 * i, p = idx & 63, hi = (idx >> 6) & 15, e4 = (idx >> 10) & 3, dir = idx >> 12, e = eg * 4 + e4;
+                const float* ap = apow + (((size_t)(dir * NG + g) * 65 + e) * NP + p) * 2; const float* bb = bbar + ((size_t)(dir * NG + g) * NP + p) * 32 + hi * 2;
+                const float pr = ap[0], pi = ap[1], br = bb[0], bi = bb[1];
+                Es[((dir * 4 + e4) * 16 + hi) * 132 + p * 2] = pr * br - pi * bi; Es[((dir * 4 + e4) * 16 + hi) * 132 + p * 2 + 1] = pr * bi + pi * br;
+            }
+#pragma unroll
+            for (int i = 0; i < 4; ++i) {
+                const int idx = C.tid + 512 * i, p = idx & 63, ho = (idx >> 6) & 15, dir = idx >> 10;
+                Cs[(dir * 16 + ho) * 132 + p * 2] = cre[((size_t)(dir * NG + g) * 16 + ho) * NP + p]; Cs[(dir * 16 + ho) * 132 + p * 2 + 1] = cim[((size_t)(dir * NG + g) * 16 + ho) * NP + p];
+            }
+            __syncthreads();
+#pragma unroll 1
+            for (int i = 0; i < 4; ++i) {
+                const int o = C.tid + 512 * i, hi = o & 15, ho = (o >> 4) & 15, e4 = (o >> 8) & 3, dir = o >> 10, e = eg * 4 + e4;
                 float val = 0.f;
-#pragma unroll
-                for (int dir = 0; dir < 2; ++dir) {
-                    if ((dir == 0 && d >= 0) || (dir == 1 && d <= 0)) {
-                        const int e = d < 0 ? -d : d;
-                        const float* ap = apow + ((size_t)(dir * NG + g) * 65 + e) * NP * 2;
-                        const float* bb = bbar + (size_t)(dir * NG + g) * NP * 32 + hi * 2;
-                        const float* cr = cre + ((size_t)(dir * NG + g) * 16 + ho) * NP; const float* ci = cim + ((size_t)(dir * NG + g) * 16 + ho) * NP;
-                        for (int p = 0; p < NP; ++p) {
-                            const float pr = ap[p * 2], pi = ap[p * 2 + 1], br = bb[p * 32], bi = bb[p * 32 + 1];
-                            const float er = pr * br - pi * bi, ei = pr * bi + pi * br;
-                            val += cr[p] * er - ci[p] * ei;
-                        }
-                    }
+                const int nd = (e == 0 && dir == 0) ? 2 : 1;
+                for (int dd2 = 0; dd2 < nd; ++dd2) {
+                    const int d2 = dir + dd2;
+                    const LAS f32x4* er = (const LAS f32x4*)(Es + ((d2 * 4 + e4) * 16 + hi) * 132); const LAS f32x4* cr4 = (const LAS f32x4*)(Cs + (d2 * 16 + ho) * 132);
+#pragma unroll 8
+                    for (int q = 0; q < 32; ++q) { const f32x4 ev = er[q], cv = cr4[q]; val += (cv[0] * ev[0] - cv[1] * ev[1]) + (cv[2] * ev[2] - cv[3] * ev[3]); }
                 }
-                kc[(size_t)it * 256 + ho * 16 + hi] = (bf16_t)f2bf(val);
-            }
-        }
-    }
-    {
+                if (!(e == 0 && dir == 1)) { const int dd = dir ? 63 - e : 63 + e; kc[((size_t)g * 127 + dd) * 256 + ho * 16 + hi] = (bf16_t)f2bf(val); }
+            }
+            __syncthreads();
+        }
+    }
+    if (parts & 8) {
         bf16_t* wg = WSP(bf16_t, WS_WG);
         for (int i = gt; i < NG * 256 * 64; i += GT) {
             const int j = i & 63, n = (i >> 6) & 255, g = i >> 14, dir = n >> 7, ri = (n >> 6) & 1, p = n & 63, e = dir ? j : 63 - j;
@@ -582,15 +679,18 @@
             u32x4* dst = (u32x4*)(wg + ((size_t)g * 256 + n) * 1024 + j * 16); dst[0] = w0; dst[1] = w1;
         }
     }
-    {
+    if (parts & 8) {
         bf16_t* mg = WSP(bf16_t, WS_MG);
         for (int i = gt; i < NG * 1024 * 32; i += GT) {
             const int kc8 = i & 31, n = (i >> 5) & 1023, g = i >> 15, t = n >> 4, ho = n & 15, k0 = kc8 * 8, dir = k0 >> 7, ri = (k0 >> 6) & 1, p0 = k0 & 63, e = dir ? 64 - t : t + 1;
-            const float* ap = apow + (((size_t)(dir * NG + g) * 65 + e) * NP + p0) * 2;
-            const float* cr = cre + ((size_t)(dir * NG + g) * 16 + ho) * NP + p0; const float* ci = cim + ((size_t)(dir * NG + g) * 16 + ho) * NP + p0;
+            const f32x4* ap4 = (const f32x4*)(apow + (((size_t)(dir * NG + g) * 65 + e) * NP + p0) * 2);
+            const f32x4* cr4 = (const f32x4*)(cre + ((size_t)(dir * NG + g) * 16 + ho) * NP + p0); const f32x4* ci4 = (const f32x4*)(cim + ((size_t)(dir * NG + g) * 16 + ho) * NP + p0);
+            const f32x4 a0 = ap4[0], a1 = ap4[1], a2 = ap4[2], a3 = ap4[3], c0 = cr4[0], c1 = cr4[1], d0 = ci4[0], d1 = ci4[1];
+            const float prs[8] = {a0[0], a0[2], a1[0], a1[2], a2[0], a2[2], a3[0], a3[2]}, pis[8] = {a0[1], a0[3], a1[1], a1[3], a2[1], a2[3], a3[1], a3[3]};
+            const float crs[8] = {c0[0], c0[1], c0[2], c0[3], c1[0], c1[1], c1[2], c1[3]}, cis[8] = {d0[0], d0[1], d0[2], d0[3], d1[0], d1[1], d1[2], d1[3]};
             float o[8];
 #pragma unroll
-            for (int q = 0; q < 8; ++q) { const float pr = ap[q * 2], pi = ap[q * 2 + 1]; o[q] = ri ? -(cr[q] * pi + ci[q] * pr) : (cr[q] * pr - ci[q] * pi); }
+            for (int q = 0; q < 8; ++q) o[q] = ri ? -(crs[q] * pis[q] + cis[q] * prs[q]) : (crs[q] * prs[q] - cis[q] * pis[q]);
             st8bf(mg + ((size_t)g * 1024 + n) * 256 + k0, o);
         }
     }
@@ -613,6 +713,33 @@
             }
             q = wave_sum(q);
             if (C.lane < 16) WSP(float, WS_ROWSS)[(size_t)row * 16 + C.lane] = C.lane == 0 ? q : 0.f;
+        }
+    }
+}
+
+__device__ __forceinline__ void phase_prep_b(Ctx& C, int l) {
+    const float* mod = WSP(float, WS_MOD) + (size_t)l * 3 * 6144;
+    const int gw = C.bid * 8 + C.wave, NGW = C.G * 8;
+#pragma unroll 1
+    for (int which = 0; which < 2; ++which) {
+        const int NV = which ? 2 * DFF : DIN;
+        const bf16_t* wt = (const bf16_t*)(C.ws + WS_WT + (which ? WT_FFIN : WT_IN));
+        const float* shb = mod + (which ? 3072 : 0);
+        float sh[3][16];
+#pragma unroll
+        for (int sdx = 0; sdx < 3; ++sdx)
+#pragma unroll
+            for (int j = 0; j < 2; ++j) { const F8 a = ld8(shb + (size_t)sdx * 6144 + j * 512 + C.lane * 8); F8ARR((&sh[sdx][j * 8]), a); }
+        float* out = which ? WSP(float, WS_CFF) : WSP(float, WS_CIN);
+        for (int v = gw; v < NV; v += NGW) {
+            float w0[8], w1[8]; ld8bf(wt + (size_t)v * D + C.lane * 8, w0); ld8bf(wt + (size_t)v * D + 512 + C.lane * 8, w1);
+            float r0 = 0.f, r1 = 0.f, r2 = 0.f;
+#pragma unroll
+            for (int j = 0; j < 8; ++j) { r0 += sh[0][j] * w0[j] + sh[0][8 + j] * w1[j]; r1 += sh[1][j] * w0[j] + sh[1][8 + j] * w1[j]; r2 += sh[2][j] * w0[j] + sh[2][8 + j] * w1[j]; }
+            r0 = wave_sum(r0); r1 = wave_sum(r1); r2 = wave_sum(r2);
+            if (C.lane == 0) {
+                const float bb = which ? 0.f : C.in[9][(size_t)l * DIN + colmap<1>(v)];
+                out[v] = r0 + bb; out[NV + v] = r1 + bb; out[2 * NV + v] = r2 + bb; }
         }
     }
 }
@@ -641,22 +768,48 @@
 }
 
 __device__ __forceinline__ void phase_scan(Ctx& C, int l) {
-    const int i = C.bid * 512 + C.tid;
-    if (i >= 2 * 2 * NG * NP) return;
-    const int p = i & 63, g = (i >> 6) & 31, dir = (i >> 11) & 1, b = i >> 12;
-    const float* ap = WSP(float, WS_APOW) + ((((size_t)(l * 2 + dir) * NG + g) * 65 + 64) * NP + p) * 2;
-    const float ar = ap[0], ai = ap[1];
-    const float* sl = WSP(float, WS_SLOC) + (size_t)g * NCHP * 256 + dir * 128 + p;
-    bf16_t* so = WSP(bf16_t, WS_SIN) + (size_t)g * NCHP * 256 + dir * 128 + p;
-    float sr = 0.f, si = 0.f;
-    for (int st = 0; st < 260; ++st) {
-        int ch;
-        if (dir == 0) ch = st < 4 ? 512 + 4 * b + st : 256 * b + (st - 4);
-        else ch = st < 4 ? 512 + 4 * b + 3 - st : 256 * b + 255 - (st - 4);
-        so[(size_t)ch * 256] = (bf16_t)f2bf(sr); so[(size_t)ch * 256 + 64] = (bf16_t)f2bf(si);
-        const float lr = sl[(size_t)ch * 256], li = sl[(size_t)ch * 256 + 64];
-        const float nr = ar * sr - ai * si + lr, ni = ar * si + ai * sr + li;
-        sr = nr; si = ni;
+    LAS float* ag = (LAS float*)C.lds;
+    for (int blk = C.bid; blk < 256; blk += C.G) {
+        const int ci = blk * 32 + (C.tid & 31), seg = C.tid >> 5;
+        const int p = ci & 63, g = (ci >> 6) & 31, dir = (ci >> 11) & 1, b = ci >> 12;
+        const float* ap = WSP(float, WS_APOW) + ((((size_t)(l * 2 + dir) * NG + g) * 65 + 64) * NP + p) * 2;
+        const float ar = ap[0], ai = ap[1];
+        const float* sl = WSP(float, WS_SLOC) + (size_t)g * NCHP * 256 + dir * 128 + p;
+        bf16_t* so = WSP(bf16_t, WS_SIN) + (size_t)g * NCHP * 256 + dir * 128 + p;
+        float lr[16], li[16];
+#pragma unroll
+        for (int k = 0; k < 16; ++k) { const int kk = seg * 16 + k, ch = dir ? 256 * b + 255 - kk : 256 * b + kk; lr[k] = sl[(size_t)ch * 256]; li[k] = sl[(size_t)ch * 256 + 64]; }
+        float xr = 0.f, xi = 0.f;
+#pragma unroll
+        for (int k = 0; k < 16; ++k) { const float nr = ar * xr - ai * xi + lr[k], ni = ar * xi + ai * xr + li[k]; xr = nr; xi = ni; }
+        ag[((seg + 1) * 32 + (C.tid & 31)) * 2] = xr; ag[((seg + 1) * 32 + (C.tid & 31)) * 2 + 1] = xi;
+        if (seg == 0) {
+            float sr = 0.f, si = 0.f;
+#pragma unroll
+            for (int st = 0; st < 4; ++st) {
+                const int ch = dir ? 512 + 4 * b + 3 - st : 512 + 4 * b + st;
+                so[(size_t)ch * 256] = (bf16_t)f2bf(sr); so[(size_t)ch * 256 + 64] = (bf16_t)f2bf(si);
+                const float cr = sl[(size_t)ch * 256], cim = sl[(size_t)ch * 256 + 64];
+                const float nr = ar * sr - ai * si + cr, ni = ar * si + ai * sr + cim; sr = nr; si = ni;
+            }
+            ag[(C.tid & 31) * 2] = sr; ag[(C.tid & 31) * 2 + 1] = si;
+        }
+        __syncthreads();
+        float a16r = ar, a16i = ai;
+#pragma unroll
+        for (int q = 0; q < 4; ++q) { const float nr = a16r * a16r - a16i * a16i, ni = 2.f * a16r * a16i; a16r = nr; a16i = ni; }
+        float sr = ag[(C.tid & 31) * 2], si = ag[(C.tid & 31) * 2 + 1];
+        for (int s2 = 0; s2 < seg; ++s2) {
+            const float gr = ag[((s2 + 1) * 32 + (C.tid & 31)) * 2], gi = ag[((s2 + 1) * 32 + (C.tid & 31)) * 2 + 1];
+            const float nr = a16r * sr - a16i * si + gr, ni = a16r * si + a16i * sr + gi; sr = nr; si = ni;
+        }
+#pragma unroll
+        for (int k = 0; k < 16; ++k) {
+            const int kk = seg * 16 + k, ch = dir ? 256 * b + 255 - kk : 256 * b + kk;
+            so[(size_t)ch * 256] = (bf16_t)f2bf(sr); so[(size_t)ch * 256 + 64] = (bf16_t)f2bf(si);
+            const float nr = ar * sr - ai * si + lr[k], ni = ar * si + ai * sr + li[k]; sr = nr; si = ni;
+        }
+        __syncthreads();
     }
 }
 
@@ -681,28 +834,39 @@
     pg8::gemm_phase<Epi, false>(C.lds, s, s, K / 64, K / 64, v, v, S, E, C.tid);
 }
 
-constexpr int PH_PER_LAYER = 10, N_PHASES = 1 + DEPTH * PH_PER_LAYER + 1;
+constexpr int PH_PER_LAYER = 11, N_PHASES = 1 + DEPTH * PH_PER_LAYER + 1;
 
 __global__ void __launch_bounds__(512, 2) mega(Args args) {
     extern __shared__ __attribute__((aligned(16))) unsigned char lds_raw[];
     Ctx C;
     C.in = args.in; C.out = args.out; C.ws = args.ws; C.lds = (LAS unsigned char*)lds_raw;
     C.G = gridDim.x; C.bid = blockIdx.x;
+    const int wave0_ = __builtin_amdgcn_readfirstlane(threadIdx.x >> 6);
+    volatile LAS unsigned* bst_ = (volatile LAS unsigned*)(C.lds + LDS_BYTES - 16);
+    if (threadIdx.x == 0) { bst_[0] = 0u; bst_[1] = 0u; }
+    __syncthreads();
+    XcdBarrier xbar; xbar.bar = (unsigned*)(args.ws + WS_BAR); xbar.x = 0; xbar.st = bst_;
+    if (args.coop) xbar = xcd_barrier_post((unsigned*)(args.ws + WS_BAR), bst_, (int)threadIdx.x);
 
     for (int ph = args.ph_lo; ph < args.ph_hi; ++ph) {
-        { int t_ = threadIdx.x; asm volatile("" : "+v"(t_)); C.tid = t_; C.lane = t_ & 63; C.wave = __builtin_amdgcn_readfirstlane(t_ >> 6); }
+      const int nrep_ = (PROBE_SP == -1 ? (ph == 0) : (PROBE_SP >= 0 && ph >= 1 && ph < N_PHASES - 1 && (ph - 1) % PH_PER_LAYER == PROBE_SP)) ? 1 + PROBE_REP : 1;
+      for (int rep_ = 0; rep_ < nrep_; ++rep_) {
+        if (rep_ > 0 && args.coop) xcd_barrier(xbar, wave0_ * 64 + (int)__builtin_amdgcn_mbcnt_hi(~0u, __builtin_amdgcn_mbcnt_lo(~0u, 0u)));
+        { int t_ = wave0_ * 64 + (int)__builtin_amdgcn_mbcnt_hi(~0u, __builtin_amdgcn_mbcnt_lo(~0u, 0u)); asm volatile("" : "+v"(t_)); C.tid = t_; C.lane = t_ & 63; C.wave = wave0_; }
         if (ph == 0) phase_p0(C);
         else if (ph == N_PHASES - 1) phase_final(C);
         else {
             const int l = (ph - 1) / PH_PER_LAYER, sp = (ph - 1) % PH_PER_LAYER;
             unsigned char* wt = C.ws + WS_WT;
+            const int MR = (l == DEPTH - 1) ? NLAT : TR;
             switch ((ONLY_SP >= 0) ? ONLY_SP : sp) {
-            case 0: phase_prep(C, l); break;
-            case 1: {
+            case 0: phase_prep(C, l, rep_); break;
+            case 1: phase_prep_b(C, l); break;
+            case 2: {
                 EpiIn E{WSP(float, WS_ROWSS), WSP(float, WS_CIN), WSP(bf16_t, WS_GB), WSP(bf16_t, WS_V), WSP(bf16_t, WS_U), WSP(bf16_t, WS_SGA), WSP(bf16_t, WS_YB)};
                 gemm_plain(C, WSP(bf16_t, WS_XS), (const bf16_t*)(wt + WT_IN), TR, DIN, D, E);
             } break;
-            case 2: {
+            case 3: {
                 pg8::Seg s; s.A = (const char*)WSP(bf16_t, WS_U); s.B = (const char*)WSP(bf16_t, WS_WG);
                 s.tA = 256 * 1024 * 2; s.gA = UROWS * 16 * 2; s.hA = 128 * 1024 * 2; s.kA = 128;
                 s.tB = 0; s.gB = 256 * 1024 * 2; s.hB = 128 * 1024 * 2; s.kB = 128;
@@ -710,10 +874,10 @@
                 pg8::Order S; S.init(3, 1, NG, C.G, C.bid);
                 EpiSloc E{WSP(float, WS_SLOC)};
                 pg8::gemm_phase<EpiSloc, false>(C.lds, s, s, 16, 16, v, v, S, E, C.tid);
-                phase_conv(C, l);
+                if (rep_ == 0) phase_conv(C, l);
             } break;
-            case 3: phase_scan(C, l); break;
-            case 4: {
+            case 4: phase_scan(C, l); break;
+            case 5: {
                 pg8::Seg s0, s1;
                 s0.A = (const char*)WSP(bf16_t, WS_U); s0.tA = 256 * 1024 * 2; s0.gA = UROWS * 16 * 2; s0.hA = 128 * 1024 * 2; s0.kA = 128;
                 s0.B = (const char*)WSP(bf16_t, WS_KC) + 2 * 63 * 256 - 1536; s0.tB = 8192; s0.gB = 127 * 256 * 2; s0.hB = 4096; s0.kB = -2048;
@@ -726,37 +890,42 @@
                     pg8::stage_rc(C.tid * 16 + 8192, R, Cc); Rb = (R & ~31) + pg8::perm32(R & 31);
                     v0.b1 = (unsigned)(Rb * 32 - (Cc >> 4) * 512 + (Cc & 15) * 2 + 1536);
                 }
-                pg8::Order S; S.init(3, 4, NG, C.G, C.bid);
+                pg8::Order S; S.init(l == DEPTH - 1 ? 2 : 3, 4, NG, C.G, C.bid);
                 EpiSsm E{WSP(bf16_t, WS_U), C.in[19] + (size_t)l * DS, WSP(bf16_t, WS_S)};
                 pg8::gemm_phase<EpiSsm, true>(C.lds, s0, s1, 16, 20, v0, v1, S, E, C.tid);
             } break;
-            case 5: {
+            case 6: {
                 EpiGlu E{C.in[21] + (size_t)l * 2048, WSP(bf16_t, WS_YB)};
-                gemm_plain(C, WSP(bf16_t, WS_S), (const bf16_t*)(wt + WT_GLU), TR, 2048, DS, E);
-            } break;
-            case 6: {
-                EpiMerge E{WSP(bf16_t, WS_SGA), WSP(bf16_t, WS_YB)};
-                gemm_plain(C, WSP(bf16_t, WS_GB), (const bf16_t*)(wt + WT_OUTA), TR, D, DC, E);
+                gemm_plain(C, WSP(bf16_t, WS_S), (const bf16_t*)(wt + WT_GLU), MR, 2048, DS, E);
             } break;
             case 7: {
+                EpiMerge E{WSP(bf16_t, WS_SGA), WSP(bf16_t, WS_YB)};
+                gemm_plain(C, WSP(bf16_t, WS_GB), (const bf16_t*)(wt + WT_OUTA), MR, D, DC, E);
+            } break;
+            case 8: {
                 const float* gsv = WSP(float, WS_GSV) + (size_t)l * 4 * 3 * D;
                 EpiRes E{C.out, WSP(float, WS_CTXX), gsv + 2 * 3 * D, gsv + 1 * 3 * D, WSP(bf16_t, WS_XS), WSP(float, WS_ROWSS), 1};
-                gemm_plain(C, WSP(bf16_t, WS_YB), (const bf16_t*)(wt + WT_O), TR, D, D, E);
-            } break;
-            case 8: {
-                EpiFf E{WSP(float, WS_ROWSS), WSP(float, WS_CFF), WSP(bf16_t, WS_HID)};
-                gemm_plain(C, WSP(bf16_t, WS_XS), (const bf16_t*)(wt + WT_FFIN), TR, 2 * DFF, D, E);
+                gemm_plain(C, WSP(bf16_t, WS_YB), (const bf16_t*)(wt + WT_O), MR, D, D, E);
             } break;
             case 9: {
+#if PROBE_EMPTY
+                if (rep_ > 0) { EpiNone E0{WSP(float, WS_CIN)}; gemm_plain(C, WSP(bf16_t, WS_XS), (const bf16_t*)(wt + WT_FFIN), MR, 2 * DFF, D, E0); break; }
+#endif
+                EpiFf E{WSP(float, WS_ROWSS), WSP(float, WS_CFF), WSP(bf16_t, WS_HID)};
+                gemm_plain(C, WSP(bf16_t, WS_XS), (const bf16_t*)(wt + WT_FFIN), MR, 2 * DFF, D, E);
+            } break;
+            case 10: {
                 const int ln = l + 1 < DEPTH ? l + 1 : l;
                 const float* gsv = WSP(float, WS_GSV);
                 EpiRes E{C.out, WSP(float, WS_CTXX), gsv + ((size_t)l * 4 + 3) * 3 * D, gsv + ((size_t)ln * 4 + 0) * 3 * D, WSP(bf16_t, WS_XS), WSP(float, WS_ROWSS), l + 1 < DEPTH ? 1 : 0};
-                gemm_plain(C, WSP(bf16_t, WS_HID), (const bf16_t*)(wt + WT_FFOUT), TR, D, DFF, E);
+                gemm_plain(C, WSP(bf16_t, WS_HID), (const bf16_t*)(wt + WT_FFOUT), MR, D, DFF, E);
             } break;
             }
         }
-        if (ph + 1 < args.ph_hi) {
-            if (args.coop) cg::this_grid().sync();
+      }
+        if (ph + 1 < args.ph_hi && args.coop) {
+            if (ph + 2 == args.ph_hi) cg::this_grid().sync();
+            else xcd_barrier(xbar, wave0_ * 64 + (int)__builtin_amdgcn_mbcnt_hi(~0u, __builtin_amdgcn_mbcnt_lo(~0u, 0u)));
         }
     }
 }
@@ -778,6 +947,7 @@
     for (int i = 0; i < 26; ++i) a.in[i] = (const float*)d_in[i];
     a.out = (float*)d_out; a.ws = (unsigned char*)d_ws; a.pad = 0;
 #if MK_COOP
+    if (hipMemsetAsync((char*)d_ws + WS_BAR, 0, 16384, stream) != hipSuccess) { fprintf(stderr, "memset failed\n"); return; }
     a.ph_lo = 0; a.ph_hi = N_PHASES; a.coop = 1;
     void* kargs[] = {&a};
     hipError_t e = hipLaunchCooperativeKernel((const void*)mega, dim3(grid), dim3(512), kargs, LDS_BYTES, stream);
```
